# Optimization experiments

Hardware: AMD Instinct MI355X
Metric: run time of the kernel (lower is better)

Reference implementation:

```python
"""Hybrid bidirectional encoder trunk (4 layers) applied to two request groups with shared weights.

Inputs:
  x_prompt (BATCH, SEQ, D_MODEL), x_sample (DEC_BATCH, DEC_SEQ, D_MODEL)
  mem_prompt (BATCH, 256, D_MODEL), mem_sample (DEC_BATCH, 256, D_MODEL)
  weights (see setup_inputs)
Outputs: (y_prompt (BATCH, SEQ, D_MODEL), y_sample (DEC_BATCH, DEC_SEQ, D_MODEL))

Layer i: token mixer (i mod 2): 0 = bidirectional S5 diagonal SSM + GLU, 1 = windowed GQA
(+-128 tokens, rotary, per-head sink). In parallel a 4-head cross-attention reads the memory
tokens. One combined input projection feeds both head groups, one output projection merges them.
x <- LN(alpha*x + mix(x)); x <- LN(alpha*x + sqrelu_mlp(x)) (DeepNorm post-norm).
"""
import math
import jax, jax.numpy as jnp
from jax import lax

D_MODEL = 2048
BATCH = 8
SEQ = 4096
DEPTH = 4
DEC_BATCH = 4
DEC_SEQ = 4096

N_MIXERS = 2
MIX_WIDTH = 3 * D_MODEL // 4
MEM_WIDTH = D_MODEL // 4
HEAD_DIM = 128
N_Q_HEADS = MIX_WIDTH // HEAD_DIM
N_KV_HEADS = 4
GQA_GROUP = N_Q_HEADS // N_KV_HEADS
KV_WIDTH = N_KV_HEADS * HEAD_DIM
WINDOW = 128
BLOCK = 128
ROPE_THETA = 10000.0
N_MEM = 256
N_MEM_HEADS = 4
MEM_HEAD_DIM = MEM_WIDTH // N_MEM_HEADS
SSM_GROUP = 16
SSM_GROUPS = MIX_WIDTH // SSM_GROUP
SSM_STATE = 64
SSM_CHUNK = 128
D_FF = 4 * D_MODEL
ALPHA = (2 * DEPTH) ** 0.25
BETA = (8 * DEPTH) ** -0.25
N_SSM_LAYERS = (DEPTH + 1) // 2
N_ATTN_LAYERS = DEPTH // 2
LN_EPS = 1e-5


def layer_norm(x, g, b):
    xf = x.astype(jnp.float32)
    mu = xf.mean(-1, keepdims=True)
    var = jnp.mean(jnp.square(xf - mu), -1, keepdims=True)
    return ((xf - mu) * lax.rsqrt(var + LN_EPS) * g.astype(jnp.float32) + b.astype(jnp.float32)).astype(x.dtype)


def _ssm_combine(left, right):
    a_l, b_l = left
    a_r, b_r = right
    return a_r * a_l, a_r * b_l + b_r


def s5_scan(u, lam_re, lam_im, log_dt, b_re, b_im, c_re, c_im):
    bsz, L = u.shape[0], u.shape[1]
    f32 = jnp.float32
    lam = lax.complex(lam_re.astype(f32), lam_im.astype(f32))
    dt = jnp.exp(log_dt.astype(f32))[:, None]
    lam_bar = jnp.exp(lam * dt)
    b_bar = ((lam_bar - 1.0) / lam)[..., None] * lax.complex(b_re.astype(f32), b_im.astype(f32))
    cmat = lax.complex(c_re.astype(f32), c_im.astype(f32))
    n_chunks = L // SSM_CHUNK
    uc = u.astype(f32).reshape(bsz, n_chunks, SSM_CHUNK, SSM_GROUPS, SSM_GROUP).swapaxes(0, 1)

    def step(carry, u_blk):
        bu = jnp.einsum('gpc,btgc->btgp', b_bar, u_blk)
        a = jnp.broadcast_to(lam_bar, bu.shape)
        a_cum, h = lax.associative_scan(_ssm_combine, (a, bu), axis=1)
        h = h + a_cum * carry[:, None]
        y = jnp.einsum('gcp,btgp->btgc', cmat, h).real
        return h[:, -1], y

    carry0 = jnp.zeros((bsz, SSM_GROUPS, SSM_STATE), jnp.complex64)
    _, ys = lax.scan(step, carry0, uc)
    return ys.swapaxes(0, 1).reshape(bsz, L, SSM_GROUPS, SSM_GROUP)


def s5_mixer(u, lam_re, lam_im, log_dt, b_re, b_im, c_re, c_im, d_skip, w_glu):
    bsz, L, _ = u.shape
    ug = u.reshape(bsz, L, SSM_GROUPS, SSM_GROUP)
    y_f = s5_scan(ug, lam_re[0], lam_im[0], log_dt[0], b_re[0], b_im[0], c_re[0], c_im[0])
    y_b = jnp.flip(s5_scan(jnp.flip(ug, 1), lam_re[1], lam_im[1], log_dt[1],
                           b_re[1], b_im[1], c_re[1], c_im[1]), 1)
    y = (y_f + y_b).reshape(bsz, L, MIX_WIDTH) + d_skip.astype(jnp.float32) * u.astype(jnp.float32)
    z = jax.nn.gelu(y).astype(u.dtype)
    a, g = jnp.split(z @ w_glu, 2, axis=-1)
    return a * jax.nn.sigmoid(g)


def rope_tables(L):
    inv_freq = ROPE_THETA ** (-jnp.arange(0, HEAD_DIM, 2, dtype=jnp.float32) / HEAD_DIM)
    ang = jnp.arange(L, dtype=jnp.float32)[:, None] * inv_freq[None, :]
    return jnp.cos(ang), jnp.sin(ang)


def apply_rope(x, cos, sin):
    x1, x2 = jnp.split(x.astype(jnp.float32), 2, axis=-1)
    c = cos[None, :, None, :]
    s = sin[None, :, None, :]
    return jnp.concatenate([x1 * c - x2 * s, x2 * c + x1 * s], axis=-1).astype(x.dtype)


def windowed_gqa(q, k, v, sink):
    bsz, L = q.shape[0], q.shape[1]
    nb = L // BLOCK
    qb = q.reshape(bsz, nb, BLOCK, N_KV_HEADS, GQA_GROUP, HEAD_DIM)

    def band(t):
        tb = t.reshape(bsz, nb, BLOCK, N_KV_HEADS, HEAD_DIM)
        tp = jnp.pad(tb, ((0, 0), (1, 1), (0, 0), (0, 0), (0, 0)))
        return jnp.concatenate([tp[:, :-2], tp[:, 1:-1], tp[:, 2:]], axis=2)

    kb, vb = band(k), band(v)
    s = jnp.einsum('bnqhgd,bnkhd->bnhgqk', qb, kb, preferred_element_type=jnp.float32) * (HEAD_DIM ** -0.5)
    qpos = jnp.arange(L).reshape(nb, BLOCK)
    kpos = (jnp.arange(nb)[:, None] - 1) * BLOCK + jnp.arange(3 * BLOCK)[None, :]
    rel = kpos[:, None, :] - qpos[:, :, None]
    valid = (jnp.abs(rel) <= WINDOW) & (kpos[:, None, :] >= 0) & (kpos[:, None, :] < L)
    s = jnp.where(valid[None, :, None, None], s, -1e30)
    sk = sink.astype(jnp.float32).reshape(N_KV_HEADS, GQA_GROUP)[None, None, :, :, None, None]
    m = jnp.maximum(s.max(-1, keepdims=True), sk)
    p = jnp.exp(s - m)
    p = p / (p.sum(-1, keepdims=True) + jnp.exp(sk - m))
    o = jnp.einsum('bnhgqk,bnkhd->bnqhgd', p.astype(v.dtype), vb)
    return o.reshape(bsz, L, N_Q_HEADS * HEAD_DIM)


def memory_attention(qm, mem, w_mem_kv):
    bsz, L = qm.shape[0], qm.shape[1]
    q = qm.reshape(bsz, L, N_MEM_HEADS, MEM_HEAD_DIM)
    k, v = jnp.split(mem @ w_mem_kv, 2, axis=-1)
    k = k.reshape(bsz, N_MEM, N_MEM_HEADS, MEM_HEAD_DIM)
    v = v.reshape(bsz, N_MEM, N_MEM_HEADS, MEM_HEAD_DIM)
    s = jnp.einsum('bqhd,bkhd->bhqk', q, k, preferred_element_type=jnp.float32) * (MEM_HEAD_DIM ** -0.5)
    p = jax.nn.softmax(s, axis=-1)
    o = jnp.einsum('bhqk,bkhd->bqhd', p.astype(v.dtype), v)
    return o.reshape(bsz, L, MEM_WIDTH)


def trunk(x, mem, ssm_w_in, ssm_lam_re, ssm_lam_im, ssm_log_dt, ssm_b_re, ssm_b_im,
          ssm_c_re, ssm_c_im, ssm_d, ssm_w_glu, attn_w_in, attn_sink, w_mem_kv, w_out,
          ln1_g, ln1_b, w_ff1, w_ff2, ln2_g, ln2_b):
    L = x.shape[1]
    cos, sin = rope_tables(L)
    bsz = x.shape[0]
    for i in range(DEPTH):
        j = i // N_MIXERS
        if i % N_MIXERS == 0:
            proj = x @ ssm_w_in[j]
            u, qm = proj[..., :MIX_WIDTH], proj[..., MIX_WIDTH:]
            y_mix = s5_mixer(u, ssm_lam_re[j], ssm_lam_im[j], ssm_log_dt[j], ssm_b_re[j], ssm_b_im[j],
                             ssm_c_re[j], ssm_c_im[j], ssm_d[j], ssm_w_glu[j])
        else:
            proj = x @ attn_w_in[j]
            q = proj[..., :MIX_WIDTH].reshape(bsz, L, N_Q_HEADS, HEAD_DIM)
            k = proj[..., MIX_WIDTH:MIX_WIDTH + KV_WIDTH].reshape(bsz, L, N_KV_HEADS, HEAD_DIM)
            v = proj[..., MIX_WIDTH + KV_WIDTH:MIX_WIDTH + 2 * KV_WIDTH].reshape(bsz, L, N_KV_HEADS, HEAD_DIM)
            qm = proj[..., MIX_WIDTH + 2 * KV_WIDTH:]
            y_mix = windowed_gqa(apply_rope(q, cos, sin), apply_rope(k, cos, sin), v, attn_sink[j])
        y_mem = memory_attention(qm, mem, w_mem_kv[i])
        mix = jnp.concatenate([y_mix.astype(x.dtype), y_mem.astype(x.dtype)], axis=-1) @ w_out[i]
        x = layer_norm(ALPHA * x + mix, ln1_g[i], ln1_b[i])
        h = jnp.square(jax.nn.relu(x @ w_ff1[i]))
        x = layer_norm(ALPHA * x + h @ w_ff2[i], ln2_g[i], ln2_b[i])
    return x


def setup_inputs(seed: int = 0) -> dict:
    key = jax.random.key(seed)
    ks = iter(jax.random.split(key, 32))
    f32 = jnp.float32

    def nrm(shape, scale):
        return jax.random.normal(next(ks), shape, f32) * scale

    nS, nA, G, P, C = N_SSM_LAYERS, N_ATTN_LAYERS, SSM_GROUPS, SSM_STATE, SSM_GROUP
    inp = {}
    inp['x_prompt'] = nrm((BATCH, SEQ, D_MODEL), 1.0)
    inp['x_sample'] = nrm((DEC_BATCH, DEC_SEQ, D_MODEL), 1.0)
    inp['mem_prompt'] = nrm((BATCH, N_MEM, D_MODEL), 1.0)
    inp['mem_sample'] = nrm((DEC_BATCH, N_MEM, D_MODEL), 1.0)
    inp['ssm_w_in'] = nrm((nS, D_MODEL, MIX_WIDTH + MEM_WIDTH), D_MODEL ** -0.5)
    inp['ssm_lam_re'] = -0.5 + nrm((nS, 2, G, P), 0.01)
    inp['ssm_lam_im'] = jnp.broadcast_to(jnp.pi * jnp.arange(P, dtype=f32), (nS, 2, G, P)) + nrm((nS, 2, G, P), 0.01)
    inp['ssm_log_dt'] = jax.random.uniform(next(ks), (nS, 2, G), f32, math.log(1e-3), math.log(1e-1))
    inp['ssm_b_re'] = nrm((nS, 2, G, P, C), (2 * C) ** -0.5)
    inp['ssm_b_im'] = nrm((nS, 2, G, P, C), (2 * C) ** -0.5)
    inp['ssm_c_re'] = nrm((nS, 2, G, C, P), (2 * P) ** -0.5)
    inp['ssm_c_im'] = nrm((nS, 2, G, C, P), (2 * P) ** -0.5)
    inp['ssm_d'] = nrm((nS, MIX_WIDTH), 1.0)
    inp['ssm_w_glu'] = nrm((nS, MIX_WIDTH, 2 * MIX_WIDTH), MIX_WIDTH ** -0.5)
    inp['attn_w_in'] = nrm((nA, D_MODEL, MIX_WIDTH + 2 * KV_WIDTH + MEM_WIDTH), D_MODEL ** -0.5)
    inp['attn_sink'] = nrm((nA, N_Q_HEADS), 0.5)
    inp['w_mem_kv'] = nrm((DEPTH, D_MODEL, 2 * MEM_WIDTH), D_MODEL ** -0.5)
    inp['w_out'] = nrm((DEPTH, D_MODEL, D_MODEL), BETA * D_MODEL ** -0.5)
    inp['ln1_g'] = 1.0 + nrm((DEPTH, D_MODEL), 0.02)
    inp['ln1_b'] = nrm((DEPTH, D_MODEL), 0.02)
    inp['w_ff1'] = nrm((DEPTH, D_MODEL, D_FF), D_MODEL ** -0.5)
    inp['w_ff2'] = nrm((DEPTH, D_FF, D_MODEL), BETA * D_FF ** -0.5)
    inp['ln2_g'] = 1.0 + nrm((DEPTH, D_MODEL), 0.02)
    inp['ln2_b'] = nrm((DEPTH, D_MODEL), 0.02)
    return inp


def reference(x_prompt, x_sample, mem_prompt, mem_sample, ssm_w_in, ssm_lam_re, ssm_lam_im, ssm_log_dt,
              ssm_b_re, ssm_b_im, ssm_c_re, ssm_c_im, ssm_d, ssm_w_glu, attn_w_in, attn_sink, w_mem_kv,
              w_out, ln1_g, ln1_b, w_ff1, w_ff2, ln2_g, ln2_b):
    y_prompt = trunk(x_prompt, mem_prompt, ssm_w_in, ssm_lam_re, ssm_lam_im, ssm_log_dt, ssm_b_re, ssm_b_im,
                     ssm_c_re, ssm_c_im, ssm_d, ssm_w_glu, attn_w_in, attn_sink, w_mem_kv, w_out,
                     ln1_g, ln1_b, w_ff1, w_ff2, ln2_g, ln2_b)
    y_sample = trunk(x_sample, mem_sample, ssm_w_in, ssm_lam_re, ssm_lam_im, ssm_log_dt, ssm_b_re, ssm_b_im,
                     ssm_c_re, ssm_c_im, ssm_d, ssm_w_glu, attn_w_in, attn_sink, w_mem_kv, w_out,
                     ln1_g, ln1_b, w_ff1, w_ff2, ln2_g, ln2_b)
    return (y_prompt, y_sample)
```

## Files before the change

kernel.hip:

```cpp
#include <hip/hip_runtime.h>
#include <cstdio>
#include <cstdint>

#ifndef MK_MULTI
#define MK_MULTI 0
#endif

#define GAS __attribute__((address_space(1)))
#define LAS __attribute__((address_space(3)))
typedef unsigned short bf16_t;
typedef short bf16x8 __attribute__((ext_vector_type(8)));
typedef float f32x4 __attribute__((ext_vector_type(4)));
typedef float f32x2 __attribute__((ext_vector_type(2)));
typedef unsigned u32x4 __attribute__((ext_vector_type(4)));
typedef unsigned u32x2 __attribute__((ext_vector_type(2)));
typedef int i32x4 __attribute__((ext_vector_type(4)));

constexpr int DM = 2048, NBATCH = 12, SEQ = 4096, MTOK = NBATCH * SEQ;
constexpr int MROWS_PROMPT = 8 * SEQ;
constexpr int MIXW = 1536, MEMW = 512, HD = 128, NQH = 12, NKVH = 4, KVW = 512, NMEM = 256;
constexpr int SSG = 96, SSP = 64, SSC = 16, DFF = 8192;
constexpr int NMEMROWS = NBATCH * NMEM;
constexpr float ALPHA = 1.6817928305074290f;
constexpr float LN_EPS = 1e-5f;
constexpr int NWAVES = 8;

constexpr size_t MiB = 1u << 20;
constexpr size_t WS_CTL = 0, CTL_ZERO_BYTES = 3 * MiB;
constexpr size_t WS_STATS = 1 * MiB;
constexpr size_t WS_PART = 3 * MiB;
constexpr size_t WS_CSBW = 2 * MiB;
constexpr size_t WS_ROPE = 6 * MiB;
constexpr size_t WS_POW = 8 * MiB;
constexpr size_t WS_BBAR = 12 * MiB;
constexpr size_t WS_KT = 16 * MiB;
constexpr size_t WS_MEMKV = 24 * MiB;
constexpr size_t WS_WIN = 48 * MiB;
constexpr size_t WS_WGLU = 60 * MiB;
constexpr size_t WS_WOUT = 69 * MiB;
constexpr size_t WS_WFF1 = 77 * MiB;
constexpr size_t WS_WFF2 = 109 * MiB;
constexpr size_t WS_SWG = 141 * MiB;
constexpr size_t WS_SWY = 153 * MiB;
constexpr size_t WS_XB = 177 * MiB;
constexpr size_t WS_R1 = 369 * MiB;
constexpr size_t WS_END = 993 * MiB;
constexpr size_t R1_UH = 0;
constexpr size_t R1_G = 288 * MiB;
constexpr size_t R1_Z = 432 * MiB;
constexpr size_t R1_QM = 576 * MiB;
constexpr size_t R1_CONCAT = 0;
constexpr size_t R1_Q = 192 * MiB;
constexpr size_t R1_K = 336 * MiB;
constexpr size_t R1_V = 384 * MiB;
#ifndef NSPLIT
#define NSPLIT 2
#endif
constexpr size_t R1_H = 0;
constexpr size_t R1_MEMB = 0;
constexpr size_t R1_WMKV = 16 * MiB;
constexpr int CW_BAR = 4096;

constexpr int RING_BYTES = 131072;
constexpr int LDSCTL_OFF = RING_BYTES, MISC_OFF = LDSCTL_OFF + 320;
constexpr int LDS_BYTES = 163840;
constexpr int FOLD_SLOT_OFF = LDSCTL_OFF + 9216;

#define LDS_WAIT() asm volatile("s_waitcnt lgkmcnt(0)" ::: "memory")
#define VM_WAIT() asm volatile("s_waitcnt vmcnt(0)" ::: "memory")
__device__ __forceinline__ unsigned f2bf(float f) { unsigned u = __builtin_bit_cast(unsigned, f); return (u + 0x7fffu + ((u >> 16) & 1u)) >> 16; }
__device__ __forceinline__ unsigned pk2(float lo, float hi) { return f2bf(lo) | (f2bf(hi) << 16); }
__device__ __forceinline__ float bf2f(unsigned short b) { return __builtin_bit_cast(float, ((unsigned)b) << 16); }
__device__ __forceinline__ float bflo(unsigned w) { return __builtin_bit_cast(float, w << 16); }
__device__ __forceinline__ float bfhi(unsigned w) { return __builtin_bit_cast(float, w & 0xffff0000u); }

namespace pg8 {
constexpr int BM = 256, BK = 64, HALF = 128, HTB = HALF * BK * 2, NXCD = 8, WGM = 4;
__host__ __device__ __forceinline__ int lds_byte(int r, int c) { const int st = (r >> 4) * 2 + (c >> 5), rr = r & 15, cc = c & 31, ob = rr * 64 + cc * 2; return st * 1024 + (ob ^ (((ob >> 9) & 1) << 5)); }
__host__ __device__ __forceinline__ void stage_rc(int b, int& R, int& C) { const int st = b / 1024, sb = b % 1024, swz = sb ^ (((sb >> 9) & 1) << 5); R = (st >> 1) * 16 + swz / 64; C = (st & 1) * 32 + (swz % 64) / 2; }
__host__ __device__ __forceinline__ int perm32(int rho) { const int n = rho >> 4, i = rho & 15; return 8 * (i >> 2) + 4 * n + (i & 3); }

struct Unit { int pm, pn; };
struct GemmPlain {
    const bf16_t* A; const bf16_t* Bt; int K, lda;
    __device__ __forceinline__ const char* a_tile(const Unit& u) const { return (const char*)(A + (size_t)u.pm * BM * lda); }
    __device__ __forceinline__ const char* b_tile(const Unit& u) const { return (const char*)(Bt + (size_t)u.pn * BM * K); }
};
struct GemmSsm {
    const bf16_t* A; const bf16_t* Bt; int K, lda;
    __device__ __forceinline__ const char* a_tile(const Unit& u) const { return (const char*)(A + (size_t)(u.pm * SSG + u.pn) * 256 * 512); }
    __device__ __forceinline__ const char* b_tile(const Unit& u) const { return (const char*)(Bt + (size_t)u.pn * 256 * K); }
};
struct StaticOrder {
    int nM, nN, nwg, G, c;
    __device__ void init(int M, int N, int G_, int c_) { nM = M / BM; nN = N / BM; nwg = nM * nN; G = G_; c = c_; }
    __device__ bool next(int i, Unit& u) const {
        const long L = (long)i * G + c; if (L >= nwg) return false;
        int wgid = (int)L; { const int q = nwg / NXCD, r = nwg % NXCD, xcd = wgid % NXCD, off = wgid / NXCD; wgid = (xcd < r ? xcd * (q + 1) : r * (q + 1) + (xcd - r) * q) + off; }
        const int nig = WGM * nN, gid = wgid / nig, fm = gid * WGM, gsz = (nM - fm) < WGM ? (nM - fm) : WGM;
        u.pm = fm + ((wgid % nig) % gsz); u.pn = (wgid % nig) / gsz; return true;
    }
    __device__ __forceinline__ void a_ready(const Unit&) const {}
    __device__ __forceinline__ void done(const Unit&) const {}
};
struct SsmOrder {
    int G, c;
    __device__ bool next(int i, Unit& u) const { const int L = i * G + c; if (L >= NBATCH * SSG) return false; u.pm = L % NBATCH; u.pn = L / NBATCH; return true; }
    __device__ __forceinline__ void a_ready(const Unit&) const {}
    __device__ __forceinline__ void done(const Unit&) const {}
};
typedef __bf16 bf16x2_t __attribute__((ext_vector_type(2)));
__device__ __forceinline__ unsigned cvt_pk_bf16(float lo, float hi) { const f32x2 v = {lo, hi}; return __builtin_bit_cast(unsigned, __builtin_convertvector(v, bf16x2_t)); }

#ifndef RELAX
#define RELAX 0
#endif
template <class E, class = void> struct EpiPre { static constexpr bool v = false; };
template <class E> struct EpiPre<E, decltype((void)E::PRE)> { static constexpr bool v = E::PRE; };
#ifndef STAGGER
#define STAGGER 0
#endif
#ifndef SPLITST
#define SPLITST 0
#endif
template <class Epi, class GM, class Sched, int PROBE = 0>
__device__ __forceinline__ void gemm_phase(LAS unsigned char* lds, int wave, const GM g, const Sched& S, const Epi& E) {
    int lane_; asm volatile("v_mbcnt_lo_u32_b32 %0, -1, 0\n\tv_mbcnt_hi_u32_b32 %0, -1, %0" : "=v"(lane_));
    const int wid = wave, lane = lane_, tid = wid * 64 + lane, wr = wid >> 2, wc = wid & 3, fr = lane & 15, fq = lane >> 4;
    const int K = g.K, nt = K / BK;
    unsigned voffA[2], voffB[2];
#pragma unroll
    for (int i = 0; i < 2; ++i) { int R, C; stage_rc(tid * 16 + i * 8192, R, C); const int Rb = Epi::PERM ? ((R & ~31) + perm32(R & 31)) : R;
        voffA[i] = (unsigned)(R * g.lda + C) * 2u; voffB[i] = (unsigned)(Rb * K + C) * 2u; }
    const size_t kstep = (size_t)(BK * 2);
    const size_t hstepA = (size_t)HALF * g.lda * 2, hstepB = (size_t)HALF * K * 2;
    const unsigned ldsw = (unsigned)wid * 1024u;
    const int aoff = lds_byte(wr * 64 + fr, fq * 8), boff = lds_byte(wc * 32 + fr, fq * 8);
#define PG8_SA(b, h) (((b) * 2 + (h)) * HTB)
#define PG8_SB(b, h) ((4 + (b) * 2 + (h)) * HTB)
#define PG8_STAGE(bufoff, gbase, voff) do { if (PROBE < 2 || (PROBE == 4 && (bufoff) >= 4 * HTB) || (PROBE == 5 && (bufoff) < 4 * HTB)) _Pragma("unroll") for (int _i = 0; _i < 2; ++_i) \
        __builtin_amdgcn_global_load_lds((const unsigned*)((const char*)(gbase) + (voff)[_i]), (LAS unsigned*)(lds + (bufoff) + ldsw + _i * 8192), 16, 0, 0); } while (0)
#define PG8_LDA(dst, b, h) do { _Pragma("unroll") for (int m = 0; m < 4; ++m) _Pragma("unroll") for (int k = 0; k < 2; ++k) dst[m][k] = *(const LAS bf16x8*)(lds + PG8_SA(b, h) + aoff + m * 2048 + k * 1024); } while (0)
#define PG8_LDB(dst, b, h) do { _Pragma("unroll") for (int n = 0; n < 2; ++n) _Pragma("unroll") for (int k = 0; k < 2; ++k) dst[n][k] = *(const LAS bf16x8*)(lds + PG8_SB(b, h) + boff + n * 2048 + k * 1024); } while (0)
#define PG8_MMA(ai, bj, At, Bt) do { __builtin_amdgcn_s_setprio(1); _Pragma("unroll") for (int m = 0; m < 4; ++m) _Pragma("unroll") for (int n = 0; n < 2; ++n) _Pragma("unroll") for (int k = 0; k < 2; ++k) \
        acc[ai][bj][m][n] = __builtin_amdgcn_mfma_f32_16x16x32_bf16(Bt[n][k], At[m][k], acc[ai][bj][m][n], 0, 0, 0); __builtin_amdgcn_s_setprio(0); } while (0)
#define PG8_WAIT_V(n) asm volatile("s_waitcnt vmcnt(" #n ")" ::: "memory")
#define PG8_WAIT_L(n) asm volatile("s_waitcnt lgkmcnt(" #n ")" ::: "memory")
#define PG8_BAR __builtin_amdgcn_s_barrier()
#define PG8_SCHED __builtin_amdgcn_sched_barrier(0)
    Unit cur, nxt; int ui = 0;
    if (!S.next(0, cur)) return;
    f32x4 acc[2][2][4][2];
#pragma unroll
    for (int a = 0; a < 2; ++a)
#pragma unroll
        for (int b = 0; b < 2; ++b)
#pragma unroll
            for (int m = 0; m < 4; ++m)
#pragma unroll
                for (int n = 0; n < 2; ++n) acc[a][b][m][n] = (f32x4){0.f, 0.f, 0.f, 0.f};
    bf16x8 At[4][2], B0[2][2], B1[2][2];
    const char* cA = g.a_tile(cur); const char* cB = g.b_tile(cur);
    S.a_ready(cur);
    if (STAGGER > 0) { const int grp = (blockIdx.x >> 3) & 7; for (int i = 0; i < grp; ++i) __builtin_amdgcn_s_sleep(STAGGER); }
    PG8_STAGE(PG8_SB(0, 0), cB, voffB); PG8_STAGE(PG8_SB(0, 1), cB + hstepB, voffB); PG8_STAGE(PG8_SA(0, 0), cA, voffA); PG8_STAGE(PG8_SA(0, 1), cA + hstepA, voffA);
    PG8_STAGE(PG8_SB(1, 0), cB + kstep, voffB); PG8_STAGE(PG8_SA(1, 0), cA + kstep, voffA); PG8_STAGE(PG8_SB(1, 1), cB + hstepB + kstep, voffB);
    if (wr == 1) PG8_BAR;
    PG8_WAIT_V(6); PG8_BAR;
    PG8_BAR;
    for (;;) {
        const bool has_next = S.next(ui + 1, nxt);
        const char* nA = has_next ? g.a_tile(nxt) : cA; const char* nB = has_next ? g.b_tile(nxt) : cB;
        if constexpr (EpiPre<Epi>::v) E.prefetch(lds, cur, ui & 1, wid, lane);
#define PG8_TRIP(W12) do { \
            const bool last = (t == nt - 2); \
            const char* a1 = cA + (size_t)(t + 1) * kstep; \
            const char* a2 = last ? nA : cA + (size_t)(t + 2) * kstep; const char* b2 = last ? nB : cB + (size_t)(t + 2) * kstep; \
            const char* a3 = a2 + kstep; const char* b3 = b2 + kstep; \
            if (last && has_next) S.a_ready(nxt); \
            PG8_LDB(B0, 0, 0); PG8_LDB(B1, 0, 1); PG8_SCHED; PG8_LDA(At, 0, 0); PG8_STAGE(PG8_SA(1, 1), a1 + hstepA, voffA); \
            W12; PG8_WAIT_L(0); PG8_BAR; PG8_MMA(0, 0, At, B0); PG8_MMA(0, 1, At, B1); PG8_BAR; PG8_SCHED; \
            PG8_LDA(At, 0, 1); PG8_STAGE(PG8_SB(0, 0), b2, voffB); PG8_STAGE(PG8_SB(0, 1), b2 + hstepB, voffB); if (!SPLITST) PG8_STAGE(PG8_SA(0, 0), a2, voffA); \
            if (SPLITST) PG8_WAIT_V(6); else { W12; } PG8_WAIT_L(0); PG8_BAR; if (SPLITST) { PG8_STAGE(PG8_SA(0, 0), a2, voffA); PG8_SCHED; } PG8_MMA(1, 0, At, B0); PG8_MMA(1, 1, At, B1); PG8_BAR; PG8_SCHED; \
            PG8_LDB(B0, 1, 0); PG8_LDB(B1, 1, 1); PG8_SCHED; PG8_LDA(At, 1, 0); PG8_STAGE(PG8_SA(0, 1), a2 + hstepA, voffA); \
            PG8_WAIT_V(8); PG8_WAIT_L(0); PG8_BAR; PG8_MMA(0, 0, At, B0); PG8_MMA(0, 1, At, B1); PG8_BAR; PG8_SCHED; \
            PG8_LDA(At, 1, 1); PG8_STAGE(PG8_SB(1, 0), b3, voffB); PG8_STAGE(PG8_SB(1, 1), b3 + hstepB, voffB); if (!SPLITST) PG8_STAGE(PG8_SA(1, 0), a3, voffA); \
            if (SPLITST) PG8_WAIT_V(6); else PG8_WAIT_V(8); PG8_WAIT_L(0); PG8_BAR; if (SPLITST) { PG8_STAGE(PG8_SA(1, 0), a3, voffA); PG8_SCHED; } PG8_MMA(1, 0, At, B0); PG8_MMA(1, 1, At, B1); PG8_BAR; PG8_SCHED; \
        } while (0)
#define PG8_W12_16 asm volatile("s_waitcnt vmcnt(24)\n\ts_cmp_lg_u32 %0, 0\n\ts_cbranch_scc1 1f\n\ts_waitcnt vmcnt(8)\n1:" :: "s"(relax) : "scc", "memory")
#define PG8_W12_32 asm volatile("s_waitcnt vmcnt(40)\n\ts_cmp_lg_u32 %0, 0\n\ts_cbranch_scc1 1f\n\ts_waitcnt vmcnt(8)\n1:" :: "s"(relax) : "scc", "memory")
        for (int t = 0; t < nt; t += 2) {
            const int relax = __builtin_amdgcn_readfirstlane((RELAX && Epi::NST > 0 && ui > 0 && t == 0) ? 1 : 0);
            if constexpr (!RELAX || Epi::NST < 16) { PG8_TRIP(PG8_WAIT_V(8)); } else if constexpr (Epi::NST >= 32) { PG8_TRIP(PG8_W12_32); } else { PG8_TRIP(PG8_W12_16); }
        }
#undef PG8_TRIP
#undef PG8_W12_16
#undef PG8_W12_32
        if (wr == 0) PG8_BAR;
        if (PROBE >= 1) {
#pragma unroll
            for (int a = 0; a < 2; ++a)
#pragma unroll
                for (int b = 0; b < 2; ++b)
#pragma unroll
                    for (int m = 0; m < 4; ++m)
#pragma unroll
                        for (int n = 0; n < 2; ++n) asm volatile("" :: "v"(acc[a][b][m][n]));
        } else
        { int fr_ = fr, fq_ = fq; asm volatile("" : "+v"(fr_), "+v"(fq_)); if constexpr (EpiPre<Epi>::v) E.run(acc, cur, wr, wc, fr_, fq_, lds + FOLD_SLOT_OFF + (ui & 1) * 4096); else E(acc, cur, wr, wc, fr_, fq_); }
        S.done(cur);
        if (!has_next) break;
#pragma unroll
        for (int a = 0; a < 2; ++a)
#pragma unroll
            for (int b = 0; b < 2; ++b)
#pragma unroll
                for (int m = 0; m < 4; ++m)
#pragma unroll
                    for (int n = 0; n < 2; ++n) acc[a][b][m][n] = (f32x4){0.f, 0.f, 0.f, 0.f};
        cur = nxt; cA = nA; cB = nB; ++ui;
        if (wr == 1) PG8_BAR;
    }
    PG8_WAIT_V(0);
    PG8_BAR;
#undef PG8_SA
#undef PG8_SB
#undef PG8_STAGE
#undef PG8_LDA
#undef PG8_LDB
#undef PG8_MMA
#undef PG8_WAIT_V
#undef PG8_WAIT_L
#undef PG8_BAR
#undef PG8_SCHED
}

typedef const f32x4 (&AccRef)[2][2][4][2];
#define EPI_ROWS_BEGIN _Pragma("unroll") for (int ai = 0; ai < 2; ++ai) _Pragma("unroll") for (int m = 0; m < 4; ++m) { const int r = u.pm * BM + ai * HALF + wr * 64 + m * 16 + fr;
#define EPI_ROWS_END }
__device__ __forceinline__ u32x4 pack8(f32x4 v0, f32x4 v1) { u32x4 w; w.x = cvt_pk_bf16(v0[0], v0[1]); w.y = cvt_pk_bf16(v0[2], v0[3]); w.z = cvt_pk_bf16(v1[0], v1[1]); w.w = cvt_pk_bf16(v1[2], v1[3]); return w; }

struct Fold { const float* st; const float* cs; const float* bw; };
__device__ __forceinline__ void row_stats(const float* st, int r, float& mu, float& rs) { const f32x2 sq = *(const f32x2*)(st + 2 * (size_t)r); mu = sq.x; rs = sq.y; }
struct EpiPlainBf16 {
    static constexpr bool PERM = true; static constexpr int NST = 16;
    bf16_t* O; int ldc;
    __device__ __forceinline__ void operator()(AccRef acc, const Unit& u, int wr, int wc, int fr, int fq) const {
        const int c0 = u.pn * BM + wc * 32 + 8 * fq;
        EPI_ROWS_BEGIN  bf16_t* rowp = O + (size_t)r * ldc + c0;
#pragma unroll
            for (int bj = 0; bj < 2; ++bj) *(u32x4*)(rowp + bj * HALF) = pack8(acc[ai][bj][m][0], acc[ai][bj][m][1]);  EPI_ROWS_END
    }
};
#define FOLD_COLS() f32x4 csv[2][2], bwv[2][2]; if (FOLD) { _Pragma("unroll") for (int bj = 0; bj < 2; ++bj) _Pragma("unroll") for (int n = 0; n < 2; ++n) { \
        const i32x4 ci_ = *(const i32x4*)(fo.cs + cfull + bj * HALF + 4 * n), bi_ = *(const i32x4*)(fo.bw + cfull + bj * HALF + 4 * n); \
        csv[bj][n] = __builtin_convertvector(ci_, f32x4) * 5.9604644775390625e-08f; bwv[bj][n] = __builtin_convertvector(bi_, f32x4) * 5.9604644775390625e-08f; } } \
    f32x2 stv[2][4]; if (FOLD) { _Pragma("unroll") for (int ai = 0; ai < 2; ++ai) _Pragma("unroll") for (int m = 0; m < 4; ++m) stv[ai][m] = *(const f32x2*)(fo.st + 2 * (size_t)(u.pm * BM + ai * HALF + wr * 64 + m * 16 + fr)); }
#define FOLD_ROW() const float mu = FOLD ? stv[ai][m].x : 0.f, rs = FOLD ? stv[ai][m].y : 1.f;
#define FOLD_COLS_LDS() f32x4 csv[2][2], bwv[2][2]; f32x2 stv[2][4]; if (FOLD) { _Pragma("unroll") for (int bj = 0; bj < 2; ++bj) _Pragma("unroll") for (int n = 0; n < 2; ++n) { \
        const i32x4 ci_ = *(const LAS i32x4*)(slot + (cl + bj * HALF + 4 * n) * 4), bi_ = *(const LAS i32x4*)(slot + 1024 + (cl + bj * HALF + 4 * n) * 4); \
        csv[bj][n] = __builtin_convertvector(ci_, f32x4) * 5.9604644775390625e-08f; bwv[bj][n] = __builtin_convertvector(bi_, f32x4) * 5.9604644775390625e-08f; } \
        _Pragma("unroll") for (int ai = 0; ai < 2; ++ai) _Pragma("unroll") for (int m = 0; m < 4; ++m) stv[ai][m] = *(const LAS f32x2*)(slot + 2048 + (ai * HALF + wr * 64 + m * 16 + fr) * 8); }
#define FOLD_COLS_LDS_F() f32x4 csv[2][2], bwv[2][2]; f32x2 stv[2][4]; if (FOLD) { _Pragma("unroll") for (int bj = 0; bj < 2; ++bj) _Pragma("unroll") for (int n = 0; n < 2; ++n) { \
        csv[bj][n] = *(const LAS f32x4*)(slot + (cl + bj * HALF + 4 * n) * 4); bwv[bj][n] = *(const LAS f32x4*)(slot + 1024 + (cl + bj * HALF + 4 * n) * 4); } \
        _Pragma("unroll") for (int ai = 0; ai < 2; ++ai) _Pragma("unroll") for (int m = 0; m < 4; ++m) stv[ai][m] = *(const LAS f32x2*)(slot + 2048 + (ai * HALF + wr * 64 + m * 16 + fr) * 8); }
#define FOLD_PREFETCH() static constexpr bool PRE = FOLD; \
    __device__ __forceinline__ void prefetch(LAS unsigned char* lds, const Unit& u, int par, int wid, int lane) const { \
        if (wid < 4) { const char* src = wid == 0 ? (const char*)(fo.cs + u.pn * BM) : wid == 1 ? (const char*)(fo.bw + u.pn * BM) : (const char*)(fo.st + 2 * (size_t)(u.pm * BM + (wid - 2) * HALF)); \
            __builtin_amdgcn_global_load_lds((const unsigned*)(src + lane * 16), (LAS unsigned*)(lds + FOLD_SLOT_OFF + par * 4096 + wid * 1024), 16, 0, 0); } }
#define FOLDV(bj, n) (FOLD ? (acc[ai][bj][m][n] - csv[bj][n] * mu) * rs + bwv[bj][n] : acc[ai][bj][m][n])
template <bool FOLD> struct EpiInSsm {
    static constexpr bool PERM = true; static constexpr int NST = 16;
    bf16_t* UH; bf16_t* QM; Fold fo;
    FOLD_PREFETCH()
    __device__ __forceinline__ void operator()(AccRef acc, const Unit& u, int wr, int wc, int fr, int fq) const { run(acc, u, wr, wc, fr, fq, nullptr); }
    __device__ __forceinline__ void run(AccRef acc, const Unit& u, int wr, int wc, int fr, int fq, const LAS unsigned char* slot) const {
        const int cl = wc * 32 + 8 * fq; const bool isu = u.pn < 6;
        FOLD_COLS_LDS()
        const int ou = ((((u.pm >> 4) * SSG + u.pn * 16 + wc * 2 + (fq >> 1)) * 256 + (u.pm & 15) * 16 + wr * 4) * 512 + fr * 16 + 8 * (fq & 1));
        const int oq = (u.pm * BM + wr * 64 + fr) * MEMW + (u.pn * BM + wc * 32 + 8 * fq - MIXW);
        char* const obase = isu ? (char*)UH : (char*)QM; const unsigned bo = 2u * (unsigned)(isu ? ou : oq);
        const unsigned sm = isu ? 1024u : 16384u, sai = isu ? 8192u : 131072u, sbj = isu ? 2097152u : 256u;
        EPI_ROWS_BEGIN  (void)r; FOLD_ROW()
#pragma unroll
            for (int bj = 0; bj < 2; ++bj) *(u32x4*)(obase + (bo + ai * sai + m * sm + bj * sbj)) = pack8(FOLDV(bj, 0), FOLDV(bj, 1));  EPI_ROWS_END
    }
};
template <bool FOLD> struct EpiInAttn {
    static constexpr bool PERM = true; static constexpr int NST = 16;
    unsigned char* r1; const float* rope; Fold fo;
    FOLD_PREFETCH()
    __device__ __forceinline__ void operator()(AccRef acc, const Unit& u, int wr, int wc, int fr, int fq) const { run(acc, u, wr, wc, fr, fq, nullptr); }
    __device__ __forceinline__ void run(AccRef acc, const Unit& u, int wr, int wc, int fr, int fq, const LAS unsigned char* slot) const {
        const int ct = u.pn * BM + wc * 32 + 8 * fq, cl = wc * 32 + 8 * fq; const bool ro = u.pn < 8;
        const size_t boff = R1_Q + (size_t)(u.pn >= 6) * (R1_K - R1_Q) + (size_t)(u.pn >= 8) * (R1_V - R1_K) + (size_t)(u.pn >= 10) * (R1_QM - R1_V);
        bf16_t* base = (bf16_t*)(r1 + boff); const int ld = u.pn < 6 ? MIXW : KVW;
        const int c0 = ct - (u.pn >= 6) * MIXW - (u.pn >= 8) * KVW - (u.pn >= 10) * KVW;
        const int i0 = 16 * wc + 4 * fq;
        FOLD_COLS_LDS()
#ifndef RP_DIST
#define RP_DIST 2
#endif
        f32x4 rc0[8], rc1[8];
#define RP_LOAD(s) do { const int pos_ = (u.pm * BM + ((s) >> 2) * HALF + wr * 64 + ((s) & 3) * 16 + fr) & 4095; rc0[s] = *(const f32x4*)(rope + (size_t)(pos_ * 64 + i0) * 2); rc1[s] = *(const f32x4*)(rope + (size_t)(pos_ * 64 + i0) * 2 + 4); } while (0)
#pragma unroll
        for (int s = 0; s < RP_DIST; ++s) RP_LOAD(s);
        EPI_ROWS_BEGIN  if (ai * 4 + m + RP_DIST < 8) RP_LOAD(ai * 4 + m + RP_DIST);
            f32x4 cs0 = rc0[ai * 4 + m], cs1 = rc1[ai * 4 + m];
            if (!ro) { cs0 = (f32x4){1.f, 0.f, 1.f, 0.f}; cs1 = cs0; }
            bf16_t* rowp = base + (size_t)r * ld + c0; FOLD_ROW()
#pragma unroll
            for (int bj = 0; bj < 2; ++bj) { const f32x4 v0 = FOLDV(bj, 0), v1 = FOLDV(bj, 1); f32x4 o0, o1;
                o0[0] = v0[0] * cs0[0] - v0[1] * cs0[1]; o0[1] = v0[1] * cs0[0] + v0[0] * cs0[1]; o0[2] = v0[2] * cs0[2] - v0[3] * cs0[3]; o0[3] = v0[3] * cs0[2] + v0[2] * cs0[3];
                o1[0] = v1[0] * cs1[0] - v1[1] * cs1[1]; o1[1] = v1[1] * cs1[0] + v1[0] * cs1[1]; o1[2] = v1[2] * cs1[2] - v1[3] * cs1[3]; o1[3] = v1[3] * cs1[2] + v1[2] * cs1[3];
                *(u32x4*)(rowp + bj * HALF) = pack8(o0, o1); }  EPI_ROWS_END
#undef RP_LOAD
    }
};
struct EpiG1 {
    static constexpr bool PERM = true; static constexpr int NST = 16;
    bf16_t* G;
    __device__ __forceinline__ void operator()(AccRef acc, const Unit& u, int wr, int wc, int fr, int fq) const {
        char* base = (char*)(G + (size_t)(u.pm * SSG + u.pn) * 65536); const unsigned bo = 2u * (unsigned)((wr * 64 + fr) * 256 + wc * 32 + 8 * fq);
#pragma unroll
        for (int ai = 0; ai < 2; ++ai)
#pragma unroll
            for (int m = 0; m < 4; ++m)
#pragma unroll
                for (int bj = 0; bj < 2; ++bj) *(u32x4*)(base + (bo + 2u * (unsigned)((ai * HALF + m * 16) * 256 + bj * HALF))) = pack8(acc[ai][bj][m][0], acc[ai][bj][m][1]);
    }
};
__device__ __forceinline__ f32x4 gelu_tanh4(f32x4 x) {
    const f32x4 t = x * (x * x * (-2.885390081777927f * 0.7978845608028654f * 0.044715f) + (-2.885390081777927f * 0.7978845608028654f));
    f32x4 r;
#pragma unroll
    for (int j = 0; j < 4; ++j) r[j] = __builtin_amdgcn_rcpf(1.0f + __builtin_amdgcn_exp2f(t[j]));
    return x * r;
}
struct EpiG2 {
    static constexpr bool PERM = true; static constexpr int NST = 16;
    bf16_t* Z;
    __device__ __forceinline__ void operator()(AccRef acc, const Unit& u, int wr, int wc, int fr, int fq) const {
        const int c0 = wc * 32 + 8 * fq;
#pragma unroll
        for (int ai = 0; ai < 2; ++ai)
#pragma unroll
            for (int m = 0; m < 4; ++m) { const int kk = ai * HALF + wr * 64 + m * 16 + fr;
#pragma unroll
                for (int bj = 0; bj < 2; ++bj) { const int c = c0 + bj * HALF; f32x4 v0 = acc[ai][bj][m][0], v1 = acc[ai][bj][m][1];
                    v0 = gelu_tanh4(v0); v1 = gelu_tanh4(v1);
                    bf16_t* p = Z + (size_t)(u.pm * SEQ + kk * 16 + (c >> 4)) * MIXW + u.pn * 16 + (c & 15);
                    *(u32x4*)p = pack8(v0, v1); } }
    }
};
struct EpiGlu {
    static constexpr bool PERM = true; static constexpr int NST = 16;
    bf16_t* O;
    __device__ __forceinline__ void operator()(AccRef acc, const Unit& u, int wr, int wc, int fr, int fq) const {
        const int c0 = u.pn * BM + wc * 32 + 8 * fq;
        EPI_ROWS_BEGIN  bf16_t* rowp = O + (size_t)r * DM;
#pragma unroll
            for (int bj = 0; bj < 2; ++bj) { const int q4 = (c0 + bj * HALF) >> 1; const f32x4 a = acc[ai][bj][m][0], gt = acc[ai][bj][m][1]; float o[4];
#pragma unroll
                for (int j = 0; j < 4; ++j) o[j] = a[j] * __builtin_amdgcn_rcpf(1.0f + __builtin_amdgcn_exp2f(-1.4426950408889634f * gt[j]));
                u32x2 w; w.x = cvt_pk_bf16(o[0], o[1]); w.y = cvt_pk_bf16(o[2], o[3]); *(u32x2*)(rowp + q4) = w; }  EPI_ROWS_END
    }
};
template <int MODE> struct EpiResidB {
    static constexpr bool PERM = true; static constexpr int NST = 16;
    const float* xa; const float* xb2; int split; const float* stp; const float* gam; const float* bet;
    bf16_t* vb; float* part; int row_off; LAS unsigned char* lds;
    static constexpr bool PRE = MODE == 1;
    __device__ __forceinline__ void prefetch(LAS unsigned char* lds_, const Unit& u, int par, int wid, int lane) const {
        if (wid < 4) { const char* src = wid == 0 ? (const char*)(gam + u.pn * BM) : wid == 1 ? (const char*)(bet + u.pn * BM) : (const char*)(stp + 2 * (size_t)(u.pm * BM + row_off + (wid - 2) * HALF));
            __builtin_amdgcn_global_load_lds((const unsigned*)(src + lane * 16), (LAS unsigned*)(lds_ + FOLD_SLOT_OFF + par * 4096 + wid * 1024), 16, 0, 0); } }
    __device__ __forceinline__ void operator()(AccRef acc, const Unit& u, int wr, int wc, int fr, int fq) const { run(acc, u, wr, wc, fr, fq, nullptr); }
    __device__ __forceinline__ void run(AccRef acc, const Unit& u, int wr, int wc, int fr, int fq, const LAS unsigned char* slot) const {
        const int c0 = u.pn * BM + wc * 32 + 8 * fq, cl = wc * 32 + 8 * fq;
        LAS f32x2* P = (LAS f32x2*)(lds + LDSCTL_OFF + 1024);
        f32x4 gv[2][2], bv[2][2];
        if (MODE == 1) {
#pragma unroll
            for (int bj = 0; bj < 2; ++bj)
#pragma unroll
                for (int n = 0; n < 2; ++n) { gv[bj][n] = *(const LAS f32x4*)(slot + (cl + bj * HALF + 4 * n) * 4); bv[bj][n] = *(const LAS f32x4*)(slot + 1024 + (cl + bj * HALF + 4 * n) * 4); } }
#ifndef RB_DIST
#define RB_DIST 8
#endif
        constexpr int DIST = MODE == 1 ? RB_DIST : 4;
        const int row0 = u.pm * BM + row_off;
        const char* xbase = MODE == 1 ? (const char*)vb : (row0 < split ? (const char*)xa : (const char*)(xb2 - (size_t)split * DM));
        const unsigned eo = (unsigned)((row0 + wr * 64 + fr) * DM + c0);
#define RB_EO(s) (eo + (unsigned)((((s) >> 3) * HALF + (((s) >> 1) & 3) * 16) * DM + ((s) & 1) * HALF))
#define RB_LOAD(s) do { if (MODE == 1) wq[s] = *(const u32x4*)(xbase + 2 * RB_EO(s)); else { xq0[s] = *(const f32x4*)(xbase + 4 * RB_EO(s)); xq1[s] = *(const f32x4*)(xbase + 4 * RB_EO(s) + 16); } } while (0)
        u32x4 wq[16]; f32x4 xq0[16], xq1[16];
#pragma unroll
        for (int s = 0; s < DIST; ++s) RB_LOAD(s);
        float s1 = 0.f, s2 = 0.f;
#pragma unroll
        for (int s = 0; s < 16; ++s) { const int ai = s >> 3, m = (s >> 1) & 3, bj = s & 1;
            if (s + DIST < 16) RB_LOAD(s + DIST);
            f32x2 st_ = {0.f, 1.f}; if (MODE == 1) st_ = *(const LAS f32x2*)(slot + 2048 + (ai * HALF + wr * 64 + m * 16 + fr) * 8);
            const float rs = st_.y, nmr = -st_.x * rs;
            f32x4 x0, x1;
            if (MODE == 1) { const u32x4 w = wq[s];
                x0 = (f32x4){bflo(w.x), bfhi(w.x), bflo(w.y), bfhi(w.y)}; x1 = (f32x4){bflo(w.z), bfhi(w.z), bflo(w.w), bfhi(w.w)};
                x0 = (x0 * rs + nmr) * gv[bj][0] + bv[bj][0]; x1 = (x1 * rs + nmr) * gv[bj][1] + bv[bj][1]; }
            else { x0 = xq0[s]; x1 = xq1[s]; }
            const f32x4 v0 = x0 * ALPHA + acc[ai][bj][m][0], v1 = x1 * ALPHA + acc[ai][bj][m][1];
            *(u32x4*)((char*)vb + 2 * RB_EO(s)) = pack8(v0, v1);
            { const f32x4 q = v0 + v1, q2 = v0 * v0 + v1 * v1; s1 += (q[0] + q[1]) + (q[2] + q[3]); s2 += (q2[0] + q2[1]) + (q2[2] + q2[3]); }
            if (bj == 1) { s1 += __shfl_xor(s1, 16); s1 += __shfl_xor(s1, 32); s2 += __shfl_xor(s2, 16); s2 += __shfl_xor(s2, 32);
                if (fq == 0) P[(ai * HALF + wr * 64 + m * 16 + fr) * 4 + wc] = (f32x2){s1, s2};
                s1 = 0.f; s2 = 0.f; } }
#undef RB_EO
#undef RB_LOAD
        asm volatile("s_waitcnt lgkmcnt(0)" ::: "memory"); __builtin_amdgcn_s_barrier(); asm volatile("" ::: "memory");
        if (wr == 0) { const int rl = wc * 64 + fq * 16 + fr; const f32x4 p01 = *(const LAS f32x4*)(P + rl * 4), p23 = *(const LAS f32x4*)(P + rl * 4 + 2);
            *(f32x2*)(part + ((size_t)(u.pm * BM + row_off + rl) * 8 + u.pn) * 2) = (f32x2){(p01[0] + p01[2]) + (p23[0] + p23[2]), (p01[1] + p01[3]) + (p23[1] + p23[3])}; }
    }
};
template <bool FOLD> struct EpiSqReluT {
    static constexpr bool PERM = true; static constexpr int NST = 16;
    bf16_t* O; int ldc; Fold fo;
    FOLD_PREFETCH()
    __device__ __forceinline__ void operator()(AccRef acc, const Unit& u, int wr, int wc, int fr, int fq) const { run(acc, u, wr, wc, fr, fq, nullptr); }
    __device__ __forceinline__ void run(AccRef acc, const Unit& u, int wr, int wc, int fr, int fq, const LAS unsigned char* slot) const {
        const int c0 = u.pn * BM + wc * 32 + 8 * fq, cl = wc * 32 + 8 * fq;
        FOLD_COLS_LDS_F()
        const unsigned bo = 2u * (unsigned)((u.pm * BM + wr * 64 + fr) * ldc + c0);
        EPI_ROWS_BEGIN  (void)r; FOLD_ROW()
#pragma unroll
            for (int bj = 0; bj < 2; ++bj) { f32x4 v0 = FOLDV(bj, 0), v1 = FOLDV(bj, 1);
#pragma unroll
                for (int j = 0; j < 4; ++j) { const float a = fmaxf(v0[j], 0.f), b = fmaxf(v1[j], 0.f); v0[j] = a * a; v1[j] = b * b; }
                *(u32x4*)((char*)O + (bo + 2u * (unsigned)((ai * HALF + m * 16) * ldc + bj * HALF))) = pack8(v0, v1); }  EPI_ROWS_END
    }
};
typedef EpiSqReluT<true> EpiSqRelu;
}

#define XB_TMO      128
#define XB_XCNT(j)  (256  + 64 * (j))
#define XB_XSUB(j)  (1280 + 64 * (j))
#define XB_XGEN(j)  (2304 + 64 * (j))
#define XB_TOP      3328
#define XB_TOPGEN   3392
#define XCD_BAR_WORDS 3456
#define XB_SPIN_CAP (1u << 22)
__device__ __forceinline__ unsigned xb_ld(unsigned* p)              { return __hip_atomic_load(p, __ATOMIC_RELAXED, __HIP_MEMORY_SCOPE_AGENT); }
__device__ __forceinline__ unsigned xb_add(unsigned* p, unsigned v) { return __hip_atomic_fetch_add(p, v, __ATOMIC_RELAXED, __HIP_MEMORY_SCOPE_AGENT); }
__device__ __forceinline__ unsigned xb_xcc_id() { return (unsigned)__builtin_amdgcn_s_getreg((3 << 11) | 20) & 0xFu; }
#define XB_SPIN(cond, bar) do { unsigned _sp = 0; while (cond) { __builtin_amdgcn_s_sleep(1); \
    if ((++_sp & 255u) == 0u) { if (xb_ld(&(bar)[XB_TMO])) break; if (_sp > XB_SPIN_CAP) { atomicAdd(&(bar)[XB_TMO], 1u); break; } } } } while (0)
struct XcdBarrier { unsigned* bar; unsigned x; volatile LAS unsigned* st; };
__device__ __forceinline__ XcdBarrier xcd_barrier_post(unsigned* bar, volatile LAS unsigned* st, bool leader) {
    XcdBarrier b; b.bar = bar; b.x = xb_xcc_id(); b.st = st;
    if (leader) (void)xb_add(&bar[XB_XCNT(b.x)], 1u);
    return b;
}
__device__ __forceinline__ void xcd_barrier_complete(unsigned* bar, unsigned x, unsigned& nloc, unsigned& nx) {
    const unsigned G = gridDim.x * gridDim.y * gridDim.z;
    unsigned sum, cnt, mine, sp = 0u;
    for (;;) {
        sum = 0u; cnt = 0u; mine = 0u;
#pragma unroll
        for (unsigned j = 0; j < 16; ++j) { const unsigned c = xb_ld(&bar[XB_XCNT(j)]); sum += c; cnt += (c > 0u) ? 1u : 0u; mine = (j == x) ? c : mine; }
        if (sum == G) break;
        __builtin_amdgcn_s_sleep(1);
        if ((++sp & 255u) == 0u) { if (xb_ld(&bar[XB_TMO])) break; if (sp > XB_SPIN_CAP) { atomicAdd(&bar[XB_TMO], 1u); break; } }
    }
    nloc = mine > 0u ? mine : 1u; nx = cnt > 0u ? cnt : 1u;
}
__device__ __forceinline__ void xcd_barrier(const XcdBarrier& b, bool leader) {
    asm volatile("s_waitcnt vmcnt(0)" ::: "memory");
    __syncthreads();
    if (leader) {
        unsigned* bar = b.bar;
        __builtin_amdgcn_s_waitcnt(0);
        unsigned nloc = b.st[0], nx = b.st[1];
        if (nloc == 0u) { xcd_barrier_complete(bar, b.x, nloc, nx); b.st[0] = nloc; b.st[1] = nx; }
        const unsigned old = xb_add(&bar[XB_XSUB(b.x)], 1u);
        const unsigned gen = old / nloc;
        if (old + 1u == (gen + 1u) * nloc) {
            __builtin_amdgcn_fence(__ATOMIC_RELEASE, "agent");
            asm volatile("s_waitcnt vmcnt(0)" ::: "memory");
            const unsigned og = xb_add(&bar[XB_TOP], 1u);
            const unsigned tg = og / nx;
            if (og + 1u == (tg + 1u) * nx) xb_add(&bar[XB_TOPGEN], 1u);
            else XB_SPIN(xb_ld(&bar[XB_TOPGEN]) == tg, bar);
            __builtin_amdgcn_fence(__ATOMIC_ACQUIRE, "agent");
            xb_add(&bar[XB_XGEN(b.x)], 1u);
            asm volatile("s_waitcnt vmcnt(0)" ::: "memory");
        } else {
            XB_SPIN(xb_ld(&bar[XB_XGEN(b.x)]) == gen, bar);
            __builtin_amdgcn_fence(__ATOMIC_ACQUIRE, "agent");
            asm volatile("s_waitcnt vmcnt(0)" ::: "memory");
        }
    }
    __syncthreads();
}

#define GB_CNT(g) (4096 + 64 * (g))
#define GB_GEN(g) (4608 + 64 * (g))
#define GB_FLAG   5120
__device__ __forceinline__ void group_barrier(unsigned* bar, bool leader) {
    asm volatile("s_waitcnt vmcnt(0)" ::: "memory");
    __syncthreads();
    if (leader) {
        const unsigned g = blockIdx.x & 7u, n = (gridDim.x + 7u - g) / 8u;
        const unsigned old = xb_add(&bar[GB_CNT(g)], 1u);
        const unsigned gen = old / n;
        if (old + 1u == (gen + 1u) * n) xb_add(&bar[GB_GEN(g)], 1u);
        else XB_SPIN(xb_ld(&bar[GB_GEN(g)]) == gen, bar);
        __builtin_amdgcn_fence(__ATOMIC_ACQUIRE, "agent");
        asm volatile("s_waitcnt vmcnt(0)" ::: "memory");
    }
    __syncthreads();
}

struct Args { const float* in[24]; float* out; unsigned char* ws; int lin_lo, lin_hi; };
typedef const __attribute__((address_space(4))) Args* CAP;
struct Frame {
    LAS unsigned char* lds; int tid, lane, wave, G, gw, NGW;
};
__device__ __forceinline__ int lane_id_opaque() { int l; asm volatile("v_mbcnt_lo_u32_b32 %0, -1, 0\n\tv_mbcnt_hi_u32_b32 %0, -1, %0" : "=v"(l)); return l; }
__device__ __forceinline__ float wave_sum(float v) {
#pragma unroll
    for (int o = 1; o < 64; o <<= 1) v += __shfl_xor(v, o);
    return v;
}
__device__ __forceinline__ void sincos_d(double x, double& s, double& c) {
    const double TWO_PI = 6.283185307179586476925286766559;
    const double n = __builtin_rint(x * (1.0 / TWO_PI)); const double r = x - n * TWO_PI, r2 = r * r;
    double ts = 1.0, tc = 1.0, ss = 1.0, cc = 1.0;
#pragma unroll 1
    for (int k = 1; k <= 14; ++k) { tc *= -r2 / (double)((2 * k - 1) * (2 * k)); ts *= -r2 / (double)((2 * k) * (2 * k + 1)); cc += tc; ss += ts; }
    s = ss * r; c = cc;
}

template <class RowMap>
__device__ __forceinline__ void transpose_item(const float* W, int K, int N, bf16_t* WT, const RowMap& rm, LAS float* scr, int item, int lane,
                                               const float* gam = nullptr, const float* bet = nullptr, float* cs = nullptr, float* bw = nullptr) {
    const int nblk = N / 32, kb = item / nblk, nb = item % nblk, k0 = 64 * kb, n0 = 32 * nb;
    const int r = lane >> 3, c4 = 4 * (lane & 7);
    f32x4 w[8];
#pragma unroll
    for (int i = 0; i < 8; ++i) w[i] = *(const f32x4*)(W + (size_t)(k0 + 8 * i + r) * N + n0 + c4);
    if (gam) {
        float gk[8], bk[8];
#pragma unroll
        for (int i = 0; i < 8; ++i) { gk[i] = gam[k0 + 8 * i + r]; bk[i] = bet[k0 + 8 * i + r]; }
        f32x4 acs = {0.f, 0.f, 0.f, 0.f}, abw = {0.f, 0.f, 0.f, 0.f};
#pragma unroll
        for (int i = 0; i < 8; ++i) { const int kk = 8 * i + r;
#pragma unroll
            for (int e = 0; e < 4; ++e) { const float gw = bf2f((unsigned short)f2bf(gk[i] * w[i][e])); scr[kk * 33 + c4 + e] = gw; acs[e] += gw; abw[e] += bk[i] * w[i][e]; } }
#pragma unroll
        for (int e = 0; e < 4; ++e) {
#pragma unroll
            for (int o = 8; o < 64; o <<= 1) { acs[e] += __shfl_xor(acs[e], o); abw[e] += __shfl_xor(abw[e], o); } }
        if (lane < 8) {
#pragma unroll
            for (int e = 0; e < 4; ++e) { const int rn = rm(n0 + c4 + e);
                __hip_atomic_fetch_add((int*)cs + rn, (int)rintf(acs[e] * 16777216.f), __ATOMIC_RELAXED, __HIP_MEMORY_SCOPE_AGENT); __hip_atomic_fetch_add((int*)bw + rn, (int)rintf(abw[e] * 16777216.f), __ATOMIC_RELAXED, __HIP_MEMORY_SCOPE_AGENT); } }
    } else {
#pragma unroll
        for (int i = 0; i < 8; ++i)
#pragma unroll
            for (int e = 0; e < 4; ++e) scr[(8 * i + r) * 33 + c4 + e] = w[i][e];
    }
    LDS_WAIT(); asm volatile("" ::: "memory");
    const int c = lane & 7;
#pragma unroll
    for (int j = 0; j < 4; ++j) { const int n = (lane >> 3) + 8 * j; const LAS float* s = scr + (8 * c) * 33 + n;
        u32x4 o; o.x = pk2(s[0 * 33], s[1 * 33]); o.y = pk2(s[2 * 33], s[3 * 33]); o.z = pk2(s[4 * 33], s[5 * 33]); o.w = pk2(s[6 * 33], s[7 * 33]);
        *(u32x4*)(WT + (size_t)rm(n0 + n) * K + k0 + 8 * c) = o; }
    LDS_WAIT(); asm volatile("" ::: "memory");
}
struct RowIdent { int off; __device__ __forceinline__ int operator()(int n) const { return n + off; } };
struct RowRope { __device__ __forceinline__ int operator()(int n) const { if (n >= MIXW + KVW) return n; const int d = n & 127, base = n - d; return base + (d < 64 ? 2 * d : 2 * (d - 64) + 1); } };
struct RowGlu { __device__ __forceinline__ int operator()(int n) const { const int e = n >= MIXW ? 1 : 0, cc = n - e * MIXW; return 8 * (cc >> 2) + 4 * e + (cc & 3); } };

__device__ __forceinline__ void cvt_rows(const Frame& F, const float* src, bf16_t* dst, size_t n8) {
    const size_t st = (size_t)F.G * 512;
    for (size_t i = (size_t)blockIdx.x * 512 + F.tid; i < n8; i += 4 * st) {
        f32x4 a[4], b[4];
#pragma unroll
        for (int u = 0; u < 4; ++u) { const size_t k = i + u * st < n8 ? i + u * st : i; a[u] = *(const f32x4*)(src + k * 8); b[u] = *(const f32x4*)(src + k * 8 + 4); }
#pragma unroll
        for (int u = 0; u < 4; ++u) if (i + u * st < n8) { u32x4 o; o.x = pk2(a[u][0], a[u][1]); o.y = pk2(a[u][2], a[u][3]); o.z = pk2(b[u][0], b[u][1]); o.w = pk2(b[u][2], b[u][3]);
            *(u32x4*)(dst + (i + u * st) * 8) = o; }
    }
}

__device__ __forceinline__ void phase_pr0(const Frame& F, CAP a) {
    unsigned char* ws = a->ws;
    bf16_t* XB = (bf16_t*)(ws + WS_XB);
    cvt_rows(F, a->in[0], XB, (size_t)MROWS_PROMPT * DM / 8);
    cvt_rows(F, a->in[1], XB + (size_t)MROWS_PROMPT * DM, (size_t)(MTOK - MROWS_PROMPT) * DM / 8);
    bf16_t* MEMB = (bf16_t*)(ws + WS_R1 + R1_MEMB);
    cvt_rows(F, a->in[2], MEMB, (size_t)8 * NMEM * DM / 8);
    cvt_rows(F, a->in[3], MEMB + (size_t)8 * NMEM * DM, (size_t)4 * NMEM * DM / 8);
    LAS float* scr = (LAS float*)(F.lds + F.wave * 16384);
    constexpr int I_MKV = (DM / 64) * (1024 / 32);
    for (int it = F.gw; it < 4 * I_MKV; it += F.NGW) { const int l = it / I_MKV, r = it % I_MKV;
        transpose_item(a->in[16] + (size_t)l * DM * 1024, DM, 1024, (bf16_t*)(ws + WS_R1 + R1_WMKV), RowIdent{l * 1024}, scr, r, F.lane); }
    float* rope = (float*)(ws + WS_ROPE);
    for (int i = blockIdx.x * 512 + F.tid; i < SEQ * 64; i += F.G * 512) { const int pos = i >> 6, f = i & 63;
        double inv = 1.0; const double rr = 0.86596432336006535;
        for (int k = 0; k < f; ++k) inv *= rr;
        double s, c; sincos_d((double)pos * inv, s, c); rope[2 * i] = (float)c; rope[2 * i + 1] = (float)s; }
    f32x2* POW = (f32x2*)(ws + WS_POW); f32x2* BBAR = (f32x2*)(ws + WS_BBAR);
    for (int i = blockIdx.x * 512 + F.tid; i < 2 * 2 * SSG * SSP; i += F.G * 512) {
        const int p = i & 63, gdj = i >> 6;
        const double lr = (double)a->in[5][i], li = (double)a->in[6][i];
        const double dt = (double)__expf(a->in[7][gdj]) ;
        double er; { const double x = lr * dt; double t = 1.0; er = 1.0;
#pragma unroll 1
            for (int k = 1; k <= 12; ++k) { t *= x / (double)k; er += t; } }
        double s1, c1; sincos_d(li * dt, s1, c1);
        const double br = er * c1, bi = er * s1;
        double pr = 1.0, pi_ = 0.0;
        for (int e = 0; e <= 16; ++e) { POW[(size_t)i * 17 + e] = (f32x2){(float)pr, (float)pi_}; const double nr = pr * br - pi_ * bi, ni = pr * bi + pi_ * br; pr = nr; pi_ = ni; }
        const double nr_ = br - 1.0, ni_ = bi, den = lr * lr + li * li; const double cr = (nr_ * lr + ni_ * li) / den, ci = (ni_ * lr - nr_ * li) / den;
        f32x4 brv[4], biv[4];
#pragma unroll
        for (int q = 0; q < 4; ++q) { brv[q] = *(const f32x4*)(a->in[8] + (size_t)i * 16 + 4 * q); biv[q] = *(const f32x4*)(a->in[9] + (size_t)i * 16 + 4 * q); }
#pragma unroll
        for (int c = 0; c < SSC; ++c) { const double b_r = (double)brv[c >> 2][c & 3], b_i = (double)biv[c >> 2][c & 3];
            BBAR[(size_t)i * 16 + c] = (f32x2){(float)(cr * b_r - ci * b_i), (float)(cr * b_i + ci * b_r)}; }
    }
}
__device__ __forceinline__ void phase_kt(const Frame& F, CAP a) {
    const f32x2* POW = (const f32x2*)(a->ws + WS_POW); const f32x2* BBAR = (const f32x2*)(a->ws + WS_BBAR); float* KT = (float*)(a->ws + WS_KT);
    for (int i = blockIdx.x * 512 + F.tid; i < 2 * 2 * SSG * 16 * 256; i += F.G * 512) {
        const int cp = i & 15, c = (i >> 4) & 15, tau = (i >> 8) & 15, gdj = i >> 12;
        const float* cre = a->in[10] + ((size_t)gdj * 16 + c) * 64; const float* cim = a->in[11] + ((size_t)gdj * 16 + c) * 64;
        float s = 0.f;
        for (int p = 0; p < SSP; ++p) { const f32x2 pw = POW[((size_t)gdj * 64 + p) * 17 + tau], bb = BBAR[((size_t)gdj * 64 + p) * 16 + cp];
            const float wr_ = pw.x * bb.x - pw.y * bb.y, wi_ = pw.x * bb.y + pw.y * bb.x;
            s += cre[p] * wr_ - cim[p] * wi_; }
        KT[i] = s;
    }
}
__device__ __forceinline__ void phase_wconv(const Frame& F, CAP a, int layer) {
    unsigned char* ws = a->ws; const int j = layer >> 1; const bool attn = layer & 1;
    LAS float* scr = (LAS float*)(F.lds + F.wave * 16384);
    float* csbw = (float*)(ws + WS_CSBW) + (size_t)layer * 32768;
    const int NIN = attn ? 3072 : 2048;
    const int I_IN = (DM / 64) * (NIN / 32), I_GLU = attn ? 0 : (MIXW / 64) * (3072 / 32), I_OUT = (DM / 64) * (DM / 32), I_F1 = (DM / 64) * (DFF / 32), I_F2 = (DFF / 64) * (DM / 32);
    const int NIT = I_IN + I_GLU + I_OUT + I_F1 + I_F2;
    for (int it = F.gw; it < NIT; it += F.NGW) {
        int r = it;
        if (r < I_IN) { const float* gp = layer > 0 ? a->in[22] + (size_t)(layer - 1) * DM : nullptr; const float* bp = layer > 0 ? a->in[23] + (size_t)(layer - 1) * DM : nullptr;
                        if (attn) transpose_item(a->in[14] + (size_t)j * DM * 3072, DM, 3072, (bf16_t*)(ws + WS_WIN), RowRope{}, scr, r, F.lane, gp, bp, csbw + 0, csbw + 8192);
                        else transpose_item(a->in[4] + (size_t)j * DM * DM, DM, DM, (bf16_t*)(ws + WS_WIN), RowIdent{0}, scr, r, F.lane, gp, bp, csbw + 0, csbw + 8192); continue; } r -= I_IN;
        if (r < I_GLU) { transpose_item(a->in[13] + (size_t)j * MIXW * 3072, MIXW, 3072, (bf16_t*)(ws + WS_WGLU), RowGlu{}, scr, r, F.lane); continue; } r -= I_GLU;
        if (r < I_OUT) { transpose_item(a->in[17] + (size_t)layer * DM * DM, DM, DM, (bf16_t*)(ws + WS_WOUT), RowIdent{0}, scr, r, F.lane); continue; } r -= I_OUT;
        if (r < I_F1) { transpose_item(a->in[20] + (size_t)layer * DM * DFF, DM, DFF, (bf16_t*)(ws + WS_WFF1), RowIdent{0}, scr, r, F.lane, a->in[18] + (size_t)layer * DM, a->in[19] + (size_t)layer * DM, csbw + 16384, csbw + 24576); continue; } r -= I_F1;
        transpose_item(a->in[21] + (size_t)layer * DFF * DM, DFF, DM, (bf16_t*)(ws + WS_WFF2), RowIdent{0}, scr, r, F.lane);
    }
    if (!attn) {
        const f32x2* POW = (const f32x2*)(ws + WS_POW) + (size_t)j * 2 * SSG * SSP * 17; const f32x2* BBAR = (const f32x2*)(ws + WS_BBAR) + (size_t)j * 2 * SSG * SSP * 16;
        const float* KT = (const float*)(ws + WS_KT) + (size_t)j * 2 * SSG * 4096;
        const float* CRE = a->in[10] + (size_t)j * 2 * SSG * 1024; const float* CIM = a->in[11] + (size_t)j * 2 * SSG * 1024; const float* DSK = a->in[12] + (size_t)j * MIXW;
        bf16_t* WG = (bf16_t*)(ws + WS_SWG); bf16_t* WY = (bf16_t*)(ws + WS_SWY);
        const int st = F.G * 512;
        for (int i0 = blockIdx.x * 512 + F.tid; i0 < SSG * 256 * 128; i0 += 4 * st) {
            unsigned o[4];
#pragma unroll
            for (int u = 0; u < 4; ++u) { const int i = i0 + u * st < SSG * 256 * 128 ? i0 + u * st : i0;
                const int k2 = (i & 127) * 2, n = (i >> 7) & 255, g = i >> 15; const int dir = n >> 7, comp = n & 1, p = (n & 127) >> 1, s = k2 >> 4, cp = k2 & 15;
                const int e = dir == 0 ? 15 - s : s; const size_t gd = (size_t)(dir * SSG + g) * 64 + p; const f32x2 pw = POW[gd * 17 + e];
                float v[2];
#pragma unroll
                for (int q = 0; q < 2; ++q) { const f32x2 bb = BBAR[gd * 16 + cp + q]; v[q] = comp == 0 ? pw.x * bb.x - pw.y * bb.y : pw.x * bb.y + pw.y * bb.x; }
                o[u] = pk2(v[0], v[1]); }
#pragma unroll
            for (int u = 0; u < 4; ++u) if (i0 + u * st < SSG * 256 * 128) *(unsigned*)(WG + (size_t)(i0 + u * st) * 2) = o[u];
        }
        for (int i0 = blockIdx.x * 512 + F.tid; i0 < SSG * 256 * 256; i0 += 4 * st) {
            unsigned o[4]; const int k2 = (i0 & 255) * 2;
            if (k2 < 256) { const int s = k2 >> 4, cp = k2 & 15;
#pragma unroll
                for (int u = 0; u < 4; ++u) { const int i = i0 + u * st < SSG * 256 * 256 ? i0 + u * st : i0; const int n = (i >> 8) & 255, g = i >> 16, t = n >> 4, c = n & 15;
                    const int df = t - s > 0 ? t - s : 0, db = s - t > 0 ? s - t : 0;
                    const f32x2 kf = *(const f32x2*)(KT + ((size_t)(0 * SSG + g) * 16 + df) * 256 + c * 16 + cp), kb = *(const f32x2*)(KT + ((size_t)(1 * SSG + g) * 16 + db) * 256 + c * 16 + cp);
                    const float dsk = DSK[g * 16 + c];
                    float v0 = 0.f, v1 = 0.f;
                    if (s <= t) { v0 += kf.x; v1 += kf.y; }
                    if (s >= t) { v0 += kb.x; v1 += kb.y; }
                    if (s == t && cp == c) v0 += dsk;
                    if (s == t && cp + 1 == c) v1 += dsk;
                    o[u] = pk2(v0, v1); }
            } else { const int dir = (k2 - 256) >> 7, p = ((k2 - 256) & 127) >> 1;
#pragma unroll
                for (int u = 0; u < 4; ++u) { const int i = i0 + u * st < SSG * 256 * 256 ? i0 + u * st : i0; const int n = (i >> 8) & 255, g = i >> 16, t = n >> 4, c = n & 15;
                    const int e = dir == 0 ? t + 1 : 16 - t;
                    const f32x2 pw = POW[((size_t)(dir * SSG + g) * 64 + p) * 17 + e]; const size_t ci = ((size_t)(dir * SSG + g) * 16 + c) * 64 + p; const float cr = CRE[ci], cim = CIM[ci];
                    o[u] = pk2(cr * pw.x - cim * pw.y, -(cr * pw.y + cim * pw.x)); }
            }
#pragma unroll
            for (int u = 0; u < 4; ++u) if (i0 + u * st < SSG * 256 * 256) *(unsigned*)(WY + (size_t)(i0 + u * st) * 2) = o[u];
        }
    }
}
__device__ __forceinline__ void phase_scan(const Frame& F, CAP a, int j) {
    unsigned char* ws = a->ws; const char* G = (const char*)(ws + WS_R1 + R1_G); char* UH = (char*)(ws + WS_R1 + R1_UH);
    const f32x2* POW = (const f32x2*)(ws + WS_POW) + (size_t)j * 2 * SSG * SSP * 17;
    for (int it = F.wave; ; it += NWAVES) { const int L = it * F.G + (int)blockIdx.x; if (L >= NBATCH * SSG) break;
        const int bg = (L % NBATCH) * SSG + L / NBATCH;
        const int g = bg % SSG, dir = F.lane >> 5, p0 = 2 * (F.lane & 31);
        const f32x2 la = POW[((size_t)(dir * SSG + g) * 64 + p0) * 17 + 16], lb = POW[((size_t)(dir * SSG + g) * 64 + p0 + 1) * 17 + 16];
        const char* gb = G + (size_t)bg * 131072; char* hb = UH + (size_t)bg * 262144 + 512;
        const int sg = dir == 0 ? 512 : -512, g0 = (dir == 0 ? 0 : 255 * 512) + 8 * F.lane, h0 = (dir == 0 ? 0 : 255 * 1024) + 8 * F.lane;
        float ar = 0.f, ai = 0.f, br = 0.f, bi = 0.f;
        u32x2 wa[16], wb[16];
#define SCAN_LOAD(w, kb) _Pragma("unroll") for (int i = 0; i < 16; ++i) w[i] = *(const u32x2*)(gb + (unsigned)(g0 + ((kb) + i) * sg));
#define SCAN_STEPS(w, kb) _Pragma("unroll") for (int i = 0; i < 16; ++i) { u32x2 o; o.x = pg8::cvt_pk_bf16(ar, ai); o.y = pg8::cvt_pk_bf16(br, bi); *(u32x2*)(hb + (unsigned)(h0 + ((kb) + i) * 2 * sg)) = o; \
            const float nar = la.x * ar - la.y * ai + bflo(w[i].x), nai = la.x * ai + la.y * ar + bfhi(w[i].x), nbr = lb.x * br - lb.y * bi + bflo(w[i].y), nbi = lb.x * bi + lb.y * br + bfhi(w[i].y); \
            ar = nar; ai = nai; br = nbr; bi = nbi; }
        SCAN_LOAD(wa, 0)
#pragma unroll 1
        for (int kb = 0; kb < 256; kb += 32) {
            SCAN_LOAD(wb, kb + 16)
            SCAN_STEPS(wa, kb)
            const int kn = kb + 32 < 256 ? kb + 32 : 240;
            SCAN_LOAD(wa, kn)
            SCAN_STEPS(wb, kb + 16)
        }
#undef SCAN_LOAD
#undef SCAN_STEPS
    }
}
__device__ __forceinline__ void phase_finalize(const Frame& F, const float* part, float* st, float* fx = nullptr) {
    if (fx) for (int i = blockIdx.x * 512 + F.tid; i < 16384; i += F.G * 512) fx[i] = (float)((const int*)fx)[i] * 5.9604644775390625e-08f;
    for (int r = blockIdx.x * 512 + F.tid; r < MTOK; r += F.G * 512) { const f32x4* p = (const f32x4*)(part + (size_t)r * 16); const f32x4 a0 = p[0], a1 = p[1], a2 = p[2], a3 = p[3];
        const float S = ((a0[0] + a0[2]) + (a1[0] + a1[2])) + ((a2[0] + a2[2]) + (a3[0] + a3[2])), Q = ((a0[1] + a0[3]) + (a1[1] + a1[3])) + ((a2[1] + a2[3]) + (a3[1] + a3[3]));
        const float mu = S * (1.0f / DM); *(f32x2*)(st + 2 * (size_t)r) = (f32x2){mu, 1.0f / sqrtf(Q * (1.0f / DM) - mu * mu + LN_EPS)}; }
}
template <class Sched> __device__ __forceinline__ void local_row_stats(const Frame& F, const Sched& S, const float* part, float* st, int row_off) {
    pg8::Unit u; int last = -1;
    for (int i = 0; S.next(i, u); ++i) { if (u.pm == last) continue; last = u.pm;
        if (F.tid < 256) { const int r = row_off + u.pm * 256 + F.tid; const f32x4* p = (const f32x4*)(part + (size_t)r * 16); const f32x4 a0 = p[0], a1 = p[1], a2 = p[2], a3 = p[3];
            const float Sm = ((a0[0] + a0[2]) + (a1[0] + a1[2])) + ((a2[0] + a2[2]) + (a3[0] + a3[2])), Q = ((a0[1] + a0[3]) + (a1[1] + a1[3])) + ((a2[1] + a2[3]) + (a3[1] + a3[3]));
            const float mu = Sm * (1.0f / DM); *(f32x2*)(st + 2 * (size_t)r) = (f32x2){mu, 1.0f / sqrtf(Q * (1.0f / DM) - mu * mu + LN_EPS)}; } }
    asm volatile("s_waitcnt vmcnt(0)" ::: "memory"); __syncthreads(); __builtin_amdgcn_fence(__ATOMIC_ACQUIRE, "agent");
}
__device__ __forceinline__ void cvt_fold(const Frame& F, float* fx) { for (int i = blockIdx.x * 512 + F.tid; i < 16384; i += F.G * 512) fx[i] = (float)((const int*)fx)[i] * 5.9604644775390625e-08f; }
__device__ __forceinline__ void phase_ln_final(const Frame& F, const bf16_t* vb, float* out, const float* gam, const float* bet) {
    u32x4 wn[4];
#pragma unroll
    for (int q = 0; q < 4; ++q) wn[q] = ((const u32x4*)(vb + (size_t)(F.gw < MTOK ? F.gw : 0) * DM) + F.lane)[64 * q];
    for (int m = F.gw; m < MTOK; m += F.NGW) {
        u32x4 wc[4];
#pragma unroll
        for (int q = 0; q < 4; ++q) wc[q] = wn[q];
        { const int mn = m + F.NGW < MTOK ? m + F.NGW : m; const u32x4* vr = (const u32x4*)(vb + (size_t)mn * DM) + F.lane;
#pragma unroll
          for (int q = 0; q < 4; ++q) wn[q] = vr[64 * q]; }
        float v[4][8]; float s = 0.f;
#pragma unroll
        for (int q = 0; q < 4; ++q) { const u32x4 w = wc[q]; v[q][0] = bflo(w.x); v[q][1] = bfhi(w.x); v[q][2] = bflo(w.y); v[q][3] = bfhi(w.y); v[q][4] = bflo(w.z); v[q][5] = bfhi(w.z); v[q][6] = bflo(w.w); v[q][7] = bfhi(w.w);
#pragma unroll
            for (int e = 0; e < 8; ++e) s += v[q][e]; }
        const float mean = wave_sum(s) * (1.f / DM); float s2 = 0.f;
#pragma unroll
        for (int q = 0; q < 4; ++q)
#pragma unroll
            for (int e = 0; e < 8; ++e) { v[q][e] -= mean; s2 += v[q][e] * v[q][e]; }
        const float rstd = 1.f / sqrtf(wave_sum(s2) * (1.f / DM) + LN_EPS);
#pragma unroll
        for (int q = 0; q < 4; ++q) { const int c = (F.lane + 64 * q) * 8; float* o = out + (size_t)m * DM + c;
#pragma unroll
            for (int h = 0; h < 2; ++h) { const f32x4 gv = *(const f32x4*)(gam + c + 4 * h), bv = *(const f32x4*)(bet + c + 4 * h);
                *(f32x4*)(o + 4 * h) = (f32x4){v[q][4 * h] * rstd, v[q][4 * h + 1] * rstd, v[q][4 * h + 2] * rstd, v[q][4 * h + 3] * rstd} * gv + bv; } }
    }
}
namespace att {
typedef short s16x4 __attribute__((ext_vector_type(4)));
typedef float f32x16 __attribute__((ext_vector_type(16)));
constexpr float SCALE = 0.088388347648318440f;
constexpr int KVB = 64;
constexpr int SHM_K = KVB * HD * 2, SHM_V = KVB * HD * 2;
constexpr int OFF_V = 0, OFF_K = 2 * SHM_V, OFF_WS = 2 * SHM_V + 2 * SHM_K, OFF_OST = 0;
#define KSWZ(row, colB) ((row) * 256 + ((colB) ^ (((row) & 7) << 4)))
#define SBAR() __builtin_amdgcn_sched_barrier(0)
__device__ __forceinline__ int crow(int r, int hi) { return (r & 3) + 8 * (r >> 2) + 4 * hi; }
__device__ __forceinline__ unsigned cvtpk(float lo, float hi) { unsigned r; asm volatile("v_cvt_pk_bf16_f32 %0, %1, %2" : "=v"(r) : "v"(lo), "v"(hi)); return r; }
__device__ __forceinline__ void partialSM(f32x16& p0, f32x16& p1, float& m_reg, float& mn, float& alpha) {
  constexpr float C = SCALE * 1.4426950408889634f;
  float pmax = p0[0];
#pragma unroll
  for (int r = 1; r < 16; ++r) pmax = fmaxf(pmax, p0[r]);
#pragma unroll
  for (int r = 0; r < 16; ++r) pmax = fmaxf(pmax, p1[r]);
  { auto rr = __builtin_amdgcn_permlane32_swap(__float_as_uint(pmax), __float_as_uint(pmax), false, false);
    pmax = fmaxf(__uint_as_float(rr[0]), __uint_as_float(rr[1])); }
  if (__all(pmax <= m_reg)) { mn = m_reg; alpha = 1.f; }
  else { mn = fmaxf(m_reg, pmax); alpha = __builtin_amdgcn_exp2f((m_reg - mn) * C); m_reg = mn; }
  const float mnC = -mn * C;
#pragma unroll
  for (int r = 0; r < 16; ++r) p0[r] = __builtin_amdgcn_exp2f(fmaf(p0[r], C, mnC));
#pragma unroll
  for (int r = 0; r < 16; ++r) p1[r] = __builtin_amdgcn_exp2f(fmaf(p1[r], C, mnC));
}
__device__ __forceinline__ void finishSM(f32x16& p0, f32x16& p1, float alpha, float& l_reg, bf16x8& pa0, bf16x8& pa1, bf16x8& pa2, bf16x8& pa3) {
  float ps = 0;
#pragma unroll
  for (int r = 0; r < 16; ++r) ps += p0[r];
#pragma unroll
  for (int r = 0; r < 16; ++r) ps += p1[r];
  { auto rr = __builtin_amdgcn_permlane32_swap(__float_as_uint(ps), __float_as_uint(ps), false, false);
    ps = __uint_as_float(rr[0]) + __uint_as_float(rr[1]); }
  l_reg = l_reg * alpha + ps;
#define PK4(P, BASE, OUT) do { unsigned a0 = cvtpk(P[BASE + 0], P[BASE + 1]), a1 = cvtpk(P[BASE + 2], P[BASE + 3]);   \
    unsigned b0 = cvtpk(P[BASE + 4], P[BASE + 5]), b1 = cvtpk(P[BASE + 6], P[BASE + 7]);                              \
    auto r0 = __builtin_amdgcn_permlane32_swap(a0, b0, false, false); auto r1 = __builtin_amdgcn_permlane32_swap(a1, b1, false, false); \
    u32x4 w = {r0[0], r1[0], r0[1], r1[1]}; OUT = *reinterpret_cast<bf16x8*>(&w); } while (0)
  PK4(p0, 0, pa0); PK4(p0, 8, pa1); PK4(p1, 0, pa2); PK4(p1, 8, pa3);
#undef PK4
}
__device__ __forceinline__ void qkt(f32x16& p0, f32x16& p1, const LAS char* Ks, const bf16x8* qr, int r32, int hi) {
  p0 = f32x16{}; p1 = f32x16{};
#pragma unroll
  for (int d0 = 0; d0 < 8; ++d0) { const int cb = (d0 * 16 + hi * 8) * 2;
    const bf16x8 b0 = *reinterpret_cast<const LAS bf16x8*>(Ks + KSWZ(r32, cb));
    const bf16x8 b1 = *reinterpret_cast<const LAS bf16x8*>(Ks + KSWZ(32 + r32, cb));
    p0 = __builtin_amdgcn_mfma_f32_32x32x16_bf16(b0, qr[d0], p0, 0, 0, 0);
    p1 = __builtin_amdgcn_mfma_f32_32x32x16_bf16(b1, qr[d0], p1, 0, 0, 0); }
}
__device__ __forceinline__ int v_st(int k, int c) { const int kk = (k & ~0xC) | ((k & 4) << 1) | ((k & 8) >> 1); return ((kk >> 3) * 4 + (c >> 5)) * 512 + ((kk & 7) * 32 + (c & 31)) * 2; }
__device__ __forceinline__ int v_rd_base(int lane) { return ((lane & 3) << 3) | (((lane >> 2) & 3) << 6) | (((lane >> 4) & 1) << 5) | (((lane >> 5) & 1) << 8); }
constexpr int v_rd_off(int d0, int ks, int half) { return d0 * 512 + ks * 4096 + half * 2048; }
template <int OFF> __device__ __forceinline__ s16x4 tr_read(int vb) { s16x4 r; asm volatile("ds_read_b64_tr_b16 %0, %1 offset:%2" : "=&v"(r) : "v"(vb), "i"(OFF) : "memory"); return r; }
template <int D0> __device__ __forceinline__ void pv_one(f32x16& od, int vb, bf16x8 pa0, bf16x8 pa1, bf16x8 pa2, bf16x8 pa3) {
  const s16x4 l0 = tr_read<v_rd_off(D0, 0, 0)>(vb), h0 = tr_read<v_rd_off(D0, 0, 1)>(vb), l1 = tr_read<v_rd_off(D0, 1, 0)>(vb), h1 = tr_read<v_rd_off(D0, 1, 1)>(vb);
  const s16x4 l2 = tr_read<v_rd_off(D0, 2, 0)>(vb), h2 = tr_read<v_rd_off(D0, 2, 1)>(vb), l3 = tr_read<v_rd_off(D0, 3, 0)>(vb), h3 = tr_read<v_rd_off(D0, 3, 1)>(vb);
  asm volatile("s_waitcnt lgkmcnt(0)" ::: "memory"); SBAR();
#define PKV(L, H) (bf16x8){L[0], L[1], L[2], L[3], H[0], H[1], H[2], H[3]}
  od = __builtin_amdgcn_mfma_f32_32x32x16_bf16(pa0, PKV(l0, h0), od, 0, 0, 0);
  od = __builtin_amdgcn_mfma_f32_32x32x16_bf16(pa1, PKV(l1, h1), od, 0, 0, 0);
  od = __builtin_amdgcn_mfma_f32_32x32x16_bf16(pa2, PKV(l2, h2), od, 0, 0, 0);
  od = __builtin_amdgcn_mfma_f32_32x32x16_bf16(pa3, PKV(l3, h3), od, 0, 0, 0);
#undef PKV
}
__device__ __forceinline__ void mask_tile(f32x16& p0, f32x16& p1, int dq) {
  const float NEG = -__builtin_inff();
#pragma unroll
  for (int r = 0; r < 16; ++r) { const int c = (r & 3) + 8 * (r >> 2);
    if ((unsigned)(dq - c) >= 257u) p0[r] = NEG;
    if ((unsigned)(dq - c - 32) >= 257u) p1[r] = NEG; }
}
__device__ __forceinline__ void partialSM2(f32x16& p0, f32x16& p1, float& m_reg, float& mn, float& alpha) {
  float pmax = p0[0];
#pragma unroll
  for (int r = 1; r < 16; ++r) pmax = fmaxf(pmax, p0[r]);
#pragma unroll
  for (int r = 0; r < 16; ++r) pmax = fmaxf(pmax, p1[r]);
  { auto rr = __builtin_amdgcn_permlane32_swap(__float_as_uint(pmax), __float_as_uint(pmax), false, false);
    pmax = fmaxf(__uint_as_float(rr[0]), __uint_as_float(rr[1])); }
  constexpr float C2 = 1.4426950408889634f * SCALE;
  if (__builtin_expect(__all(pmax <= m_reg), 1)) { mn = m_reg; alpha = 1.f; }
  else { mn = fmaxf(m_reg, pmax); alpha = __builtin_amdgcn_exp2f((m_reg - mn) * C2); m_reg = mn; }
  const float mnL = -mn * C2;
#pragma unroll
  for (int r = 0; r < 16; ++r) p0[r] = fmaf(p0[r], C2, mnL);
#pragma unroll
  for (int r = 0; r < 16; ++r) p1[r] = fmaf(p1[r], C2, mnL);
#pragma unroll
  for (int r = 0; r < 16; ++r) p0[r] = __builtin_amdgcn_exp2f(p0[r]);
}
__device__ __forceinline__ void finishSM2(f32x16& p0, f32x16& p1, float alpha, float& l_reg, bf16x8& pa0, bf16x8& pa1, bf16x8& pa2, bf16x8& pa3) {
#pragma unroll
  for (int r = 0; r < 16; ++r) p1[r] = __builtin_amdgcn_exp2f(p1[r]);
  float ps = 0;
#pragma unroll
  for (int r = 0; r < 16; ++r) ps += p0[r];
#pragma unroll
  for (int r = 0; r < 16; ++r) ps += p1[r];
  { auto rr = __builtin_amdgcn_permlane32_swap(__float_as_uint(ps), __float_as_uint(ps), false, false);
    ps = __uint_as_float(rr[0]) + __uint_as_float(rr[1]); }
  l_reg = l_reg * alpha + ps;
#define PK4(P, B_, OUT) do { unsigned a0 = cvtpk(P[B_+0], P[B_+1]), a1 = cvtpk(P[B_+2], P[B_+3]);                          \
      unsigned b0 = cvtpk(P[B_+4], P[B_+5]), b1 = cvtpk(P[B_+6], P[B_+7]);                                             \
      auto r0 = __builtin_amdgcn_permlane32_swap(a0, b0, false, false); auto r1 = __builtin_amdgcn_permlane32_swap(a1, b1, false, false); \
      u32x4 w = {r0[0], r1[0], r0[1], r1[1]}; OUT = *reinterpret_cast<bf16x8*>(&w); } while (0)
  PK4(p0, 0, pa0); PK4(p0, 8, pa1); PK4(p1, 0, pa2); PK4(p1, 8, pa3);
#undef PK4
}
template <int KB, bool SK>
__device__ __forceinline__ void qkt2(f32x16& p0, f32x16& p1, const LAS char* K_lds, int r32, int hi, const bf16x8* qr, bool act) {
  if (SK && !act) { const float NEG = -__builtin_inff();
#pragma unroll
    for (int r = 0; r < 16; ++r) { p0[r] = NEG; p1[r] = NEG; } return; }
  p0 = f32x16{}; p1 = f32x16{};
  const LAS char* kb[4];
#pragma unroll
  for (int dd = 0; dd < 4; ++dd) kb[dd] = K_lds + KB * SHM_K + KSWZ(r32, (dd * 16 + hi * 8) * 2);
#pragma unroll
  for (int d0 = 0; d0 < 8; ++d0) { const LAS char* a = kb[d0 & 3] + (d0 >> 2) * 128;
    const bf16x8 b0 = *reinterpret_cast<const LAS bf16x8*>(a);
    const bf16x8 b1 = *reinterpret_cast<const LAS bf16x8*>(a + 32 * 256);
    p0 = __builtin_amdgcn_mfma_f32_32x32x16_bf16(b0, qr[d0], p0, 0, 0, 0);
    p1 = __builtin_amdgcn_mfma_f32_32x32x16_bf16(b1, qr[d0], p1, 0, 0, 0); }
}
template <int VB, bool SK>
__device__ __forceinline__ void pv_tile2(f32x16* o, int vb0, bf16x8 pa0, bf16x8 pa1, bf16x8 pa2, bf16x8 pa3, bool act) {
  if (SK && !act) return;
#define TRRD(dst, off) asm volatile("ds_read_b64_tr_b16 %0, %1 offset:%2" : "=&v"(dst) : "v"(vb0), "i"(off) : "memory")
#define PV_D0(d0) do { s16x4 l0, l1, l2, l3, h0, h1, h2, h3; constexpr int b_ = VB * SHM_V + v_rd_off(d0, 0, 0); \
      TRRD(l0, b_); TRRD(h0, b_ + 2048); TRRD(l1, b_ + 4096); TRRD(h1, b_ + 6144); TRRD(l2, b_ + 8192); TRRD(h2, b_ + 10240); TRRD(l3, b_ + 12288); TRRD(h3, b_ + 14336); \
      asm volatile("s_waitcnt lgkmcnt(0)" ::: "memory"); SBAR(); \
      o[d0] = __builtin_amdgcn_mfma_f32_32x32x16_bf16(pa0, (bf16x8){l0[0], l0[1], l0[2], l0[3], h0[0], h0[1], h0[2], h0[3]}, o[d0], 0, 0, 0);   \
      o[d0] = __builtin_amdgcn_mfma_f32_32x32x16_bf16(pa1, (bf16x8){l1[0], l1[1], l1[2], l1[3], h1[0], h1[1], h1[2], h1[3]}, o[d0], 0, 0, 0);   \
      o[d0] = __builtin_amdgcn_mfma_f32_32x32x16_bf16(pa2, (bf16x8){l2[0], l2[1], l2[2], l2[3], h2[0], h2[1], h2[2], h2[3]}, o[d0], 0, 0, 0);   \
      o[d0] = __builtin_amdgcn_mfma_f32_32x32x16_bf16(pa3, (bf16x8){l3[0], l3[1], l3[2], l3[3], h3[0], h3[1], h3[2], h3[3]}, o[d0], 0, 0, 0); } while (0)
  PV_D0(0); PV_D0(1); PV_D0(2); PV_D0(3);
#undef PV_D0
#undef TRRD
}
struct Seam { bf16x8 qr[8]; bf16x8 st_v0, st_v1, st_k0, st_k1; };
constexpr int OFF2_V = 0, OFF2_K = 2 * SHM_V, OFF2_WS = 2 * SHM_V + 2 * SHM_K, OFF2_OST = OFF2_WS + 8 * 256;
template <bool WIN, int LDQ, int LDK, int LDO, class Gen>
__device__ __forceinline__ void attn_units(LAS char* lds, int wid, int lane, const Gen& G, int u0, int ustride, int ucount) {
  if (u0 >= ucount) return;
  constexpr bool SK = WIN;
  const int tid = wid * 64 + lane, r32 = lane & 31, hi = lane >> 5;
  LAS char* V_lds = lds + OFF2_V; LAS char* K_lds = lds + OFF2_K;
  LAS float* wsf = (LAS float*)(lds + OFF2_WS) + wid * 64; LAS float* li_l = wsf; LAS float* al_l = wsf + 32;
  LAS char* ost = lds + OFF2_OST + wid * 4096;
  const int sr = tid >> 4, sc = (tid & 15) * 8, vst0 = v_st(sr, sc), vst1 = v_st(32 + sr, sc), kws = KSWZ(sr, sc * 2);
  const int vb0 = (int)(unsigned)(size_t)V_lds + v_rd_base(lane);
  const unsigned kvo0 = (unsigned)((sr * LDK + sc) * 2), kvo1 = (unsigned)(((32 + sr) * LDK + sc) * 2), qo = (unsigned)((((wid * 32 + r32) * LDQ) + hi * 8) * 2);
  Seam S;
#define VMW() asm volatile("s_waitcnt vmcnt(0)" ::: "memory")
#define VMWN(n) asm volatile("s_waitcnt vmcnt(%0)" :: "i"(n) : "memory")
#define SLOAD_H(Kp, Vp, k0) do { const char* kb_ = (const char*)((Kp) + (size_t)(k0) * LDK); const char* vb_ = (const char*)((Vp) + (size_t)(k0) * LDK);     \
                                 S.st_v0 = *(const bf16x8*)(vb_ + kvo0); S.st_v1 = *(const bf16x8*)(vb_ + kvo1); S.st_k0 = *(const bf16x8*)(kb_ + kvo0); S.st_k1 = *(const bf16x8*)(kb_ + kvo1); } while (0)
#define SWRITE_HK(bf) do { *(LAS bf16x8*)(K_lds + (bf) * SHM_K + kws) = S.st_k0; *(LAS bf16x8*)(K_lds + (bf) * SHM_K + kws + 32 * 256) = S.st_k1; } while (0)
#define SWRITE_HV(bf) do { *(LAS bf16x8*)(V_lds + (bf) * SHM_V + vst0) = S.st_v0; *(LAS bf16x8*)(V_lds + (bf) * SHM_V + vst1) = S.st_v1; } while (0)
#define SWRITE_H(bf) do { SWRITE_HV(bf); SWRITE_HK(bf); } while (0)
#define LOADQ(P) do { const char* qb_ = (const char*)G.qb(P); _Pragma("unroll") for (int d0 = 0; d0 < 8; ++d0) S.qr[d0] = *(const bf16x8*)(qb_ + qo + d0 * 32); } while (0)
#define UMAP(uu) ((ucount % 8 == 0 && ustride % 8 == 0) ? (((uu) % ustride) & 7) * (ucount / 8) + ((uu) / ustride) * (ustride / 8) + (((uu) % ustride) >> 3) : (uu))
  int c = __builtin_amdgcn_readfirstlane(UMAP(u0));
  { LOADQ(c); const int kb0 = G.t_lo(c) * KVB; SLOAD_H(G.kh(c), G.vh(c), kb0); VMW(); SWRITE_HK(0); }
  __syncthreads();
  for (int u = u0; u < ucount; u += ustride) {
    const bool has_next = u + ustride < ucount; const int n = __builtin_amdgcn_readfirstlane(has_next ? UMAP(u + ustride) : c);
    const int j_lo = G.t_lo(c), NT = G.t_hi(c) - j_lo;
    const int kbn = G.t_lo(n) * KVB;
    const int qlo = G.qpos0(c) + wid * 32, qm = qlo + r32 - 4 * hi + 128;
    float m_reg = G.m_init(c), l_reg = G.l_init(); f32x16 o[4] = {};
    const bf16_t* Kh = G.kh(c); const bf16_t* Vh = G.vh(c);
#define RESC(a) do { if (__any((a) < 1.f)) { if (hi == 0) al_l[r32] = (a); asm volatile("s_waitcnt lgkmcnt(0)" ::: "memory");              \
                     _Pragma("unroll") for (int d_ = 0; d_ < 4; ++d_) _Pragma("unroll") for (int r = 0; r < 16; ++r) o[d_][r] *= al_l[crow(r, hi)]; } } while (0)
#define KBASE(t) ((j_lo + (t)) * KVB)
#define ACT(t) (!WIN || (KBASE(t) <= qlo + 31 + 128 && KBASE(t) + KVB - 1 >= qlo - 128))
#define MASKT(P0_, P1_, t) do { if (WIN) { const int kb_ = KBASE(t); if (ACT(t) && !(kb_ >= qlo - 97 && kb_ <= qlo + 65)) mask_tile(P0_, P1_, qm - kb_); } } while (0)
#define SEAM_K0() do { VMWN(8); SWRITE_HK(0); SBAR(); } while (0)
    f32x16 pA0, pA1, pB0, pB1; float mnA, mnB, alA, alB; bf16x8 pa0, pa1, pa2, pa3;
    SWRITE_HV(0); SBAR();
    if (NT > 1) SLOAD_H(Kh, Vh, KBASE(1));
    SBAR(); qkt2<0, SK>(pA0, pA1, K_lds, r32, hi, S.qr, ACT(0));
    MASKT(pA0, pA1, 0); partialSM2(pA0, pA1, m_reg, mnA, alA);
    if (NT > 1) { VMW(); SWRITE_H(1); }
    __syncthreads();
#define HALF_STEP(PX0, PX1, mnX, alX, PY0, PY1, alY, t, KB, VB, SB) do {                                                      \
        SBAR(); qkt2<KB, SK>(PX0, PX1, K_lds, r32, hi, S.qr, ACT(t));                                                         \
        finishSM2(PY0, PY1, alY, l_reg, pa0, pa1, pa2, pa3); SBAR();                                                          \
        if ((t) + 1 < NT) { SLOAD_H(Kh, Vh, KBASE((t) + 1)); SBAR(); }                                                        \
        pv_tile2<VB, SK>(o, vb0, pa0, pa1, pa2, pa3, ACT((t) - 1)); MASKT(PX0, PX1, (t)); partialSM2(PX0, PX1, m_reg, mnX, alX); \
        __syncthreads();                                                                                                      \
        if ((t) + 1 < NT) { VMW(); SWRITE_H(SB); }                                                                            \
        RESC(alX); __syncthreads(); } while (0)
    for (int t = 1; t + 1 < NT; t += 2) {
      HALF_STEP(pB0, pB1, mnB, alB, pA0, pA1, alA, t, 1, 0, 0);
      HALF_STEP(pA0, pA1, mnA, alA, pB0, pB1, alB, t + 1, 0, 1, 1);
    }
    const bool even = (NT & 1) == 0;
    if (even) { SBAR(); qkt2<1, SK>(pB0, pB1, K_lds, r32, hi, S.qr, ACT(NT - 1)); SBAR(); }
    SLOAD_H(G.kh(n), G.vh(n), kbn); SBAR();
    LOADQ(n);
    SBAR();
    finishSM2(pA0, pA1, alA, l_reg, pa0, pa1, pa2, pa3); SBAR();
    pv_tile2<0, SK>(o, vb0, pa0, pa1, pa2, pa3, ACT(even ? NT - 2 : NT - 1));
    if (even) { MASKT(pB0, pB1, NT - 1); partialSM2(pB0, pB1, m_reg, mnB, alB); __syncthreads(); RESC(alB);
      finishSM2(pB0, pB1, alB, l_reg, pa0, pa1, pa2, pa3); SBAR(); pv_tile2<1, SK>(o, vb0, pa0, pa1, pa2, pa3, ACT(NT - 1)); }
    SBAR(); SEAM_K0();
    if (hi == 0) li_l[r32] = l_reg; asm volatile("s_waitcnt lgkmcnt(0)" ::: "memory");
    char* obase = (char*)(G.ob(c) + (size_t)(wid * 32) * LDO); const unsigned loff = (unsigned)(((lane >> 4) * LDO + (lane & 15) * 8) * 2);
#pragma unroll
    for (int hf = 0; hf < 2; ++hf) {
#pragma unroll
      for (int rr = 0; rr < 8; ++rr) { const int r = hf * 8 + rr; const int orow = crow(r, hi); const float rl = __builtin_amdgcn_rcpf(li_l[orow]);
#pragma unroll
        for (int d0 = 0; d0 < 4; ++d0) *(LAS unsigned short*)(ost + (orow & 15) * 256 + (d0 * 32 + r32) * 2) = (unsigned short)f2bf(o[d0][r] * rl); }
      asm volatile("s_waitcnt lgkmcnt(0)" ::: "memory");
#pragma unroll
      for (int i = 0; i < 4; ++i) { const int ch = i * 64 + lane, row = ch >> 4, c16 = ch & 15;
        const u32x4 v = *(const LAS u32x4*)(ost + row * 256 + c16 * 16); *(u32x4*)(obase + (size_t)((hf * 16 + i * 4) * LDO * 2) + loff) = v; }
      asm volatile("s_waitcnt lgkmcnt(0)" ::: "memory");
    }
    __syncthreads();
    c = n;
#undef RESC
#undef KBASE
#undef ACT
#undef MASKT
#undef SEAM_K0
#undef HALF_STEP
  }
#undef VMW
#undef VMWN
#undef SLOAD_H
#undef SWRITE_HK
#undef SWRITE_HV
#undef SWRITE_H
#undef LOADQ
#undef UMAP
}
#undef KSWZ
#undef SBAR
}
struct GenWin {
    const bf16_t* Q; const bf16_t* Kb; const bf16_t* Vb; bf16_t* O; const float* sink;
    __device__ __forceinline__ int qblk(int u) const { return (u / 3) & 15; }
    __device__ __forceinline__ int head(int u) const { return ((u / 48) & 3) * 3 + u % 3; }
    __device__ __forceinline__ size_t row0(int u) const { return (size_t)(u / 192) * SEQ + 256 * qblk(u); }
    __device__ __forceinline__ const bf16_t* qb(int u) const { return Q + row0(u) * MIXW + head(u) * HD; }
    __device__ __forceinline__ const bf16_t* kh(int u) const { return Kb + (size_t)(u / 192) * SEQ * KVW + ((u / 48) & 3) * HD; }
    __device__ __forceinline__ const bf16_t* vh(int u) const { return Vb + (size_t)(u / 192) * SEQ * KVW + ((u / 48) & 3) * HD; }
    __device__ __forceinline__ bf16_t* ob(int u) const { return O + row0(u) * DM + head(u) * HD; }
    __device__ __forceinline__ int t_lo(int u) const { const int q = qblk(u); return 4 * q - 2 < 0 ? 0 : 4 * q - 2; }
    __device__ __forceinline__ int t_hi(int u) const { const int q = qblk(u); return 4 * q + 6 > 64 ? 64 : 4 * q + 6; }
    __device__ __forceinline__ int qpos0(int u) const { return 256 * qblk(u); }
    __device__ __forceinline__ float m_init(int u) const { return sink[head(u)] * (1.0f / att::SCALE); }
    __device__ __forceinline__ float l_init() const { return 1.0f; }
};
__device__ __forceinline__ void phase_attn_mfma(const Frame& F, CAP a, int jl) {
    unsigned char* ws = a->ws;
    const GenWin G{(const bf16_t*)(ws + WS_R1 + R1_Q), (const bf16_t*)(ws + WS_R1 + R1_K), (const bf16_t*)(ws + WS_R1 + R1_V), (bf16_t*)(ws + WS_R1 + R1_CONCAT), a->in[15] + (size_t)jl * NQH};
    att::attn_units<true, MIXW, KVW, DM>((LAS char*)F.lds, F.wave, F.lane, G, (int)blockIdx.x, F.G, NBATCH * NQH * 16);
}
struct GenMem {
    const bf16_t* QM; const bf16_t* KV; bf16_t* O; int layer;
    __device__ __forceinline__ size_t row0(int u) const { return (size_t)(u >> 6) * SEQ + 256 * (u & 15); }
    __device__ __forceinline__ const bf16_t* qb(int u) const { return QM + row0(u) * MEMW + ((u >> 4) & 3) * HD; }
    __device__ __forceinline__ const bf16_t* kh(int u) const { return KV + (size_t)(u >> 6) * NMEM * 4096 + layer * 1024 + ((u >> 4) & 3) * HD; }
    __device__ __forceinline__ const bf16_t* vh(int u) const { return kh(u) + 512; }
    __device__ __forceinline__ bf16_t* ob(int u) const { return O + row0(u) * DM + MIXW + ((u >> 4) & 3) * HD; }
    __device__ __forceinline__ int t_lo(int) const { return 0; }
    __device__ __forceinline__ int t_hi(int) const { return 4; }
    __device__ __forceinline__ int qpos0(int) const { return 0; }
    __device__ __forceinline__ float m_init(int) const { return -1e30f; }
    __device__ __forceinline__ float l_init() const { return 0.f; }
};
__device__ __forceinline__ void phase_memattn_mfma(const Frame& F, CAP a, int layer, bf16_t* O) {
    unsigned char* ws = a->ws;
    const GenMem G{(const bf16_t*)(ws + WS_R1 + R1_QM), (const bf16_t*)(ws + WS_MEMKV), O, layer};
    att::attn_units<false, MEMW, 4096, DM>((LAS char*)F.lds, F.wave, F.lane, G, (int)blockIdx.x, F.G, NBATCH * 4 * 16);
}

__device__ __forceinline__ CAP get_args() { CAP p = (CAP)__builtin_amdgcn_kernarg_segment_ptr(); asm volatile("" : "+s"(p)); return p; }
__device__ __forceinline__ bool run_ok(int id) { CAP a = get_args(); return a->lin_lo <= id && id < a->lin_hi; }
__device__ __forceinline__ Frame make_frame(unsigned char* lds_raw, int wave_s) {
    Frame F; const int l_ = lane_id_opaque();
    F.lds = (LAS unsigned char*)lds_raw; F.lane = l_; F.wave = wave_s; F.tid = wave_s * 64 + l_;
    F.G = gridDim.x; F.gw = blockIdx.x * NWAVES + F.wave; F.NGW = F.G * NWAVES; return F;
}
__global__ void __launch_bounds__(NWAVES * 64, 2) mk_fwd(Args args_unused) {
    extern __shared__ __attribute__((aligned(16))) unsigned char lds_raw[];
    int wave_s = __builtin_amdgcn_readfirstlane((int)threadIdx.x >> 6); asm volatile("" : "+s"(wave_s));
    { const int t = wave_s * 64 + lane_id_opaque(); for (int u = t; u < (LDS_BYTES - LDSCTL_OFF) / 4; u += NWAVES * 64) ((LAS unsigned*)((LAS unsigned char*)lds_raw + LDSCTL_OFF))[u] = 0u; }
    __syncthreads();
#if !MK_MULTI
    { CAP a = get_args(); if (wave_s == 0 && lane_id_opaque() == 0 && xb_xcc_id() != (blockIdx.x & 7u)) (void)xb_add((unsigned*)(a->ws + WS_CTL) + CW_BAR + GB_FLAG, 1u); }
    { CAP a = get_args(); (void)xcd_barrier_post((unsigned*)(a->ws + WS_CTL) + CW_BAR, (volatile LAS unsigned*)((LAS unsigned char*)lds_raw + MISC_OFF) + 8, wave_s == 0 && lane_id_opaque() == 0); }
#define SEAM() do { CAP a_ = get_args(); XcdBarrier bar_; bar_.bar = (unsigned*)(a_->ws + WS_CTL) + CW_BAR; bar_.x = xb_xcc_id(); bar_.st = (volatile LAS unsigned*)((LAS unsigned char*)lds_raw + MISC_OFF) + 8; xcd_barrier(bar_, wave_s == 0 && lane_id_opaque() == 0); } while (0)
#define GSEAM() do { CAP a_ = get_args(); unsigned* gb_ = (unsigned*)(a_->ws + WS_CTL) + CW_BAR; \
        const bool fast_ = (gridDim.x & 7u) == 0u && (MTOK / NSPLIT / pg8::BM / pg8::WGM) % pg8::NXCD == 0 && __builtin_amdgcn_readfirstlane(xb_ld(&gb_[GB_FLAG])) == 0u; \
        if (fast_) group_barrier(gb_, wave_s == 0 && lane_id_opaque() == 0); else SEAM(); } while (0)
#else
#define SEAM() do {} while (0)
#define GSEAM() do {} while (0)
#endif
#define RUN(id) run_ok(id)
#define PH() CAP a = get_args(); Frame F = make_frame(lds_raw, wave_s); unsigned char* const ws = a->ws; (void)ws; (void)F
#define STATS(which) ((float*)(ws + WS_STATS) + (size_t)(which) * MTOK * 2)
#define PARTP ((float*)(ws + WS_PART))
#define CSBW(l) ((float*)(ws + WS_CSBW) + (size_t)(l) * 32768)

    if (RUN(0)) { PH(); phase_pr0(F, a); } SEAM();
    if (RUN(1)) {
        { PH();
        pg8::GemmPlain g{(const bf16_t*)(ws + WS_R1 + R1_MEMB), (const bf16_t*)(ws + WS_R1 + R1_WMKV), DM, DM};
        pg8::StaticOrder S; S.init(NMEMROWS, 4096, F.G, (int)blockIdx.x);
        pg8::EpiPlainBf16 E{(bf16_t*)(ws + WS_MEMKV), 4096};
        pg8::gemm_phase(F.lds, F.wave, g, S, E); }
        { PH(); phase_kt(F, a); }
    } SEAM();

    { constexpr int layer = 0; constexpr int base = 2 + 32 * layer; constexpr bool attn = layer & 1; constexpr int j = layer >> 1; (void)j;

                if constexpr (layer == 0) { if (RUN(base + 0)) { PH(); phase_wconv(F, a, layer); } SEAM(); }
        if constexpr (!attn) {
                    if (RUN(base + 1)) { PH();
                cvt_fold(F, CSBW(layer) + 16384);
                pg8::GemmPlain g{(const bf16_t*)(ws + WS_XB), (const bf16_t*)(ws + WS_WIN), DM, DM}; pg8::StaticOrder S; S.init(MTOK, 2048, F.G, (int)blockIdx.x);
                pg8::EpiInSsm<(layer > 0)> E{(bf16_t*)(ws + WS_R1 + R1_UH), (bf16_t*)(ws + WS_R1 + R1_QM), pg8::Fold{STATS(1), CSBW(layer), CSBW(layer) + 8192}};
                pg8::gemm_phase(F.lds, F.wave, g, S, E);
            } SEAM();
        if (RUN(base + 2)) {
            { PH();
                pg8::GemmSsm g{(const bf16_t*)(ws + WS_R1 + R1_UH), (const bf16_t*)(ws + WS_SWG), 256, 512}; pg8::SsmOrder S{F.G, (int)blockIdx.x};
                pg8::EpiG1 E{(bf16_t*)(ws + WS_R1 + R1_G)};
                pg8::gemm_phase(F.lds, F.wave, g, S, E); }
            __builtin_amdgcn_fence(__ATOMIC_ACQUIRE, "agent");
            { PH(); phase_scan(F, a, j); }
            asm volatile("s_waitcnt vmcnt(0)" ::: "memory"); __syncthreads(); __builtin_amdgcn_fence(__ATOMIC_ACQUIRE, "agent");
            { PH();
                pg8::GemmSsm g{(const bf16_t*)(ws + WS_R1 + R1_UH), (const bf16_t*)(ws + WS_SWY), 512, 512}; pg8::SsmOrder S{F.G, (int)blockIdx.x};
                pg8::EpiG2 E{(bf16_t*)(ws + WS_R1 + R1_Z)};
                pg8::gemm_phase(F.lds, F.wave, g, S, E); }
        } SEAM();
            constexpr size_t ZOFF = WS_R1 + R1_Z, CCOFF = WS_R1 + R1_CONCAT;
                    if (RUN(base + 5)) {
                { PH();
                pg8::GemmPlain g{(const bf16_t*)(ws + ZOFF), (const bf16_t*)(ws + WS_WGLU), MIXW, MIXW}; pg8::StaticOrder S; S.init(MTOK, 3072, F.G, (int)blockIdx.x);
                pg8::EpiGlu E{(bf16_t*)(ws + CCOFF)};
                pg8::gemm_phase(F.lds, F.wave, g, S, E); }
                { PH(); phase_memattn_mfma(F, a, layer, (bf16_t*)(ws + CCOFF)); }
            } SEAM();
                    if (RUN(base + 6)) { PH();
                pg8::GemmPlain g{(const bf16_t*)(ws + CCOFF), (const bf16_t*)(ws + WS_WOUT), DM, DM}; pg8::StaticOrder S; S.init(MTOK, DM, F.G, (int)blockIdx.x);
                if constexpr (layer == 0) { pg8::EpiResidB<0> E{a->in[0], a->in[1], MROWS_PROMPT, nullptr, nullptr, nullptr, (bf16_t*)(ws + WS_XB), PARTP, 0, F.lds};
                    pg8::gemm_phase(F.lds, F.wave, g, S, E); }
                else { constexpr int lp = layer > 0 ? layer - 1 : 0; pg8::EpiResidB<1> E{nullptr, nullptr, 0, STATS(1), a->in[22] + (size_t)lp * DM, a->in[23] + (size_t)lp * DM, (bf16_t*)(ws + WS_XB), PARTP, 0, F.lds};
                    pg8::gemm_phase(F.lds, F.wave, g, S, E); }
            } SEAM();
        } else {
                    if (RUN(base + 1)) { PH();
                cvt_fold(F, CSBW(layer) + 16384);
                pg8::GemmPlain g{(const bf16_t*)(ws + WS_XB), (const bf16_t*)(ws + WS_WIN), DM, DM}; pg8::StaticOrder S; S.init(MTOK, 3072, F.G, (int)blockIdx.x);
                pg8::EpiInAttn<true> E{ws + WS_R1, (const float*)(ws + WS_ROPE), pg8::Fold{STATS(1), CSBW(layer), CSBW(layer) + 8192}};
                pg8::gemm_phase(F.lds, F.wave, g, S, E);
            } SEAM();
                    if (RUN(base + 2)) { { PH(); phase_attn_mfma(F, a, j); } { PH(); phase_memattn_mfma(F, a, layer, (bf16_t*)(ws + WS_R1 + R1_CONCAT)); } } SEAM();
                    if (RUN(base + 6)) { PH();
                pg8::GemmPlain g{(const bf16_t*)(ws + WS_R1 + R1_CONCAT), (const bf16_t*)(ws + WS_WOUT), DM, DM}; pg8::StaticOrder S; S.init(MTOK, DM, F.G, (int)blockIdx.x);
                constexpr int lp = layer > 0 ? layer - 1 : 0; pg8::EpiResidB<1> E{nullptr, nullptr, 0, STATS(1), a->in[22] + (size_t)lp * DM, a->in[23] + (size_t)lp * DM, (bf16_t*)(ws + WS_XB), PARTP, 0, F.lds};
                pg8::gemm_phase(F.lds, F.wave, g, S, E);
            } SEAM();
        }

        { constexpr int half = 0; constexpr int roff = half * (MTOK / NSPLIT);

                        if (RUN(base + 8 + 2 * half)) { PH();
                pg8::GemmPlain g{(const bf16_t*)(ws + WS_XB) + (size_t)roff * DM, (const bf16_t*)(ws + WS_WFF1), DM, DM}; pg8::StaticOrder S; S.init(MTOK / NSPLIT, DFF, F.G, (int)blockIdx.x);
                local_row_stats(F, S, PARTP, STATS(0), roff);
                pg8::EpiSqRelu E{(bf16_t*)(ws + WS_R1 + R1_H), DFF, pg8::Fold{STATS(0) + 2 * (size_t)roff, CSBW(layer) + 16384, CSBW(layer) + 24576}};
                pg8::gemm_phase(F.lds, F.wave, g, S, E);
            } GSEAM();
                        if (RUN(base + 9 + 2 * half)) { PH();
                pg8::GemmPlain g{(const bf16_t*)(ws + WS_R1 + R1_H), (const bf16_t*)(ws + WS_WFF2), DFF, DFF}; pg8::StaticOrder S; S.init(MTOK / NSPLIT, DM, F.G, (int)blockIdx.x);
                pg8::EpiResidB<1> E{nullptr, nullptr, 0, STATS(0), a->in[18] + (size_t)layer * DM, a->in[19] + (size_t)layer * DM, (bf16_t*)(ws + WS_XB), PARTP, roff, F.lds};
                pg8::gemm_phase(F.lds, F.wave, g, S, E);
            } if constexpr (half + 1 < NSPLIT) GSEAM(); else SEAM();
                }
        { constexpr int half = 1; constexpr int roff = half * (MTOK / NSPLIT);

                        if (RUN(base + 8 + 2 * half)) { PH();
                pg8::GemmPlain g{(const bf16_t*)(ws + WS_XB) + (size_t)roff * DM, (const bf16_t*)(ws + WS_WFF1), DM, DM}; pg8::StaticOrder S; S.init(MTOK / NSPLIT, DFF, F.G, (int)blockIdx.x);
                local_row_stats(F, S, PARTP, STATS(0), roff);
                pg8::EpiSqRelu E{(bf16_t*)(ws + WS_R1 + R1_H), DFF, pg8::Fold{STATS(0) + 2 * (size_t)roff, CSBW(layer) + 16384, CSBW(layer) + 24576}};
                pg8::gemm_phase(F.lds, F.wave, g, S, E);
            } GSEAM();
                        if (RUN(base + 9 + 2 * half)) { PH();
                pg8::GemmPlain g{(const bf16_t*)(ws + WS_R1 + R1_H), (const bf16_t*)(ws + WS_WFF2), DFF, DFF}; pg8::StaticOrder S; S.init(MTOK / NSPLIT, DM, F.G, (int)blockIdx.x);
                pg8::EpiResidB<1> E{nullptr, nullptr, 0, STATS(0), a->in[18] + (size_t)layer * DM, a->in[19] + (size_t)layer * DM, (bf16_t*)(ws + WS_XB), PARTP, roff, F.lds};
                pg8::gemm_phase(F.lds, F.wave, g, S, E);
            } if constexpr (half + 1 < NSPLIT) GSEAM(); else SEAM();
                }
            if constexpr (layer < 3) { if (RUN(base + 24)) { { PH(); phase_finalize(F, PARTP, STATS(1)); } { PH(); phase_wconv(F, a, layer + 1); } } SEAM(); }
                if constexpr (layer == 3) { if (RUN(base + 25)) { PH(); phase_ln_final(F, (const bf16_t*)(ws + WS_XB), a->out, a->in[22] + (size_t)layer * DM, a->in[23] + (size_t)layer * DM); } }
        }
    { constexpr int layer = 1; constexpr int base = 2 + 32 * layer; constexpr bool attn = layer & 1; constexpr int j = layer >> 1; (void)j;

                if constexpr (layer == 0) { if (RUN(base + 0)) { PH(); phase_wconv(F, a, layer); } SEAM(); }
        if constexpr (!attn) {
                    if (RUN(base + 1)) { PH();
                cvt_fold(F, CSBW(layer) + 16384);
                pg8::GemmPlain g{(const bf16_t*)(ws + WS_XB), (const bf16_t*)(ws + WS_WIN), DM, DM}; pg8::StaticOrder S; S.init(MTOK, 2048, F.G, (int)blockIdx.x);
                pg8::EpiInSsm<(layer > 0)> E{(bf16_t*)(ws + WS_R1 + R1_UH), (bf16_t*)(ws + WS_R1 + R1_QM), pg8::Fold{STATS(1), CSBW(layer), CSBW(layer) + 8192}};
                pg8::gemm_phase(F.lds, F.wave, g, S, E);
            } SEAM();
        if (RUN(base + 2)) {
            { PH();
                pg8::GemmSsm g{(const bf16_t*)(ws + WS_R1 + R1_UH), (const bf16_t*)(ws + WS_SWG), 256, 512}; pg8::SsmOrder S{F.G, (int)blockIdx.x};
                pg8::EpiG1 E{(bf16_t*)(ws + WS_R1 + R1_G)};
                pg8::gemm_phase(F.lds, F.wave, g, S, E); }
            __builtin_amdgcn_fence(__ATOMIC_ACQUIRE, "agent");
            { PH(); phase_scan(F, a, j); }
            asm volatile("s_waitcnt vmcnt(0)" ::: "memory"); __syncthreads(); __builtin_amdgcn_fence(__ATOMIC_ACQUIRE, "agent");
            { PH();
                pg8::GemmSsm g{(const bf16_t*)(ws + WS_R1 + R1_UH), (const bf16_t*)(ws + WS_SWY), 512, 512}; pg8::SsmOrder S{F.G, (int)blockIdx.x};
                pg8::EpiG2 E{(bf16_t*)(ws + WS_R1 + R1_Z)};
                pg8::gemm_phase(F.lds, F.wave, g, S, E); }
        } SEAM();
            constexpr size_t ZOFF = WS_R1 + R1_Z, CCOFF = WS_R1 + R1_CONCAT;
                    if (RUN(base + 5)) {
                { PH();
                pg8::GemmPlain g{(const bf16_t*)(ws + ZOFF), (const bf16_t*)(ws + WS_WGLU), MIXW, MIXW}; pg8::StaticOrder S; S.init(MTOK, 3072, F.G, (int)blockIdx.x);
                pg8::EpiGlu E{(bf16_t*)(ws + CCOFF)};
                pg8::gemm_phase(F.lds, F.wave, g, S, E); }
                { PH(); phase_memattn_mfma(F, a, layer, (bf16_t*)(ws + CCOFF)); }
            } SEAM();
                    if (RUN(base + 6)) { PH();
                pg8::GemmPlain g{(const bf16_t*)(ws + CCOFF), (const bf16_t*)(ws + WS_WOUT), DM, DM}; pg8::StaticOrder S; S.init(MTOK, DM, F.G, (int)blockIdx.x);
                if constexpr (layer == 0) { pg8::EpiResidB<0> E{a->in[0], a->in[1], MROWS_PROMPT, nullptr, nullptr, nullptr, (bf16_t*)(ws + WS_XB), PARTP, 0, F.lds};
                    pg8::gemm_phase(F.lds, F.wave, g, S, E); }
                else { constexpr int lp = layer > 0 ? layer - 1 : 0; pg8::EpiResidB<1> E{nullptr, nullptr, 0, STATS(1), a->in[22] + (size_t)lp * DM, a->in[23] + (size_t)lp * DM, (bf16_t*)(ws + WS_XB), PARTP, 0, F.lds};
                    pg8::gemm_phase(F.lds, F.wave, g, S, E); }
            } SEAM();
        } else {
                    if (RUN(base + 1)) { PH();
                cvt_fold(F, CSBW(layer) + 16384);
                pg8::GemmPlain g{(const bf16_t*)(ws + WS_XB), (const bf16_t*)(ws + WS_WIN), DM, DM}; pg8::StaticOrder S; S.init(MTOK, 3072, F.G, (int)blockIdx.x);
                pg8::EpiInAttn<true> E{ws + WS_R1, (const float*)(ws + WS_ROPE), pg8::Fold{STATS(1), CSBW(layer), CSBW(layer) + 8192}};
                pg8::gemm_phase(F.lds, F.wave, g, S, E);
            } SEAM();
                    if (RUN(base + 2)) { { PH(); phase_attn_mfma(F, a, j); } { PH(); phase_memattn_mfma(F, a, layer, (bf16_t*)(ws + WS_R1 + R1_CONCAT)); } } SEAM();
                    if (RUN(base + 6)) { PH();
                pg8::GemmPlain g{(const bf16_t*)(ws + WS_R1 + R1_CONCAT), (const bf16_t*)(ws + WS_WOUT), DM, DM}; pg8::StaticOrder S; S.init(MTOK, DM, F.G, (int)blockIdx.x);
                constexpr int lp = layer > 0 ? layer - 1 : 0; pg8::EpiResidB<1> E{nullptr, nullptr, 0, STATS(1), a->in[22] + (size_t)lp * DM, a->in[23] + (size_t)lp * DM, (bf16_t*)(ws + WS_XB), PARTP, 0, F.lds};
                pg8::gemm_phase(F.lds, F.wave, g, S, E);
            } SEAM();
        }

        { constexpr int half = 0; constexpr int roff = half * (MTOK / NSPLIT);

                        if (RUN(base + 8 + 2 * half)) { PH();
                pg8::GemmPlain g{(const bf16_t*)(ws + WS_XB) + (size_t)roff * DM, (const bf16_t*)(ws + WS_WFF1), DM, DM}; pg8::StaticOrder S; S.init(MTOK / NSPLIT, DFF, F.G, (int)blockIdx.x);
                local_row_stats(F, S, PARTP, STATS(0), roff);
                pg8::EpiSqRelu E{(bf16_t*)(ws + WS_R1 + R1_H), DFF, pg8::Fold{STATS(0) + 2 * (size_t)roff, CSBW(layer) + 16384, CSBW(layer) + 24576}};
                pg8::gemm_phase(F.lds, F.wave, g, S, E);
            } GSEAM();
                        if (RUN(base + 9 + 2 * half)) { PH();
                pg8::GemmPlain g{(const bf16_t*)(ws + WS_R1 + R1_H), (const bf16_t*)(ws + WS_WFF2), DFF, DFF}; pg8::StaticOrder S; S.init(MTOK / NSPLIT, DM, F.G, (int)blockIdx.x);
                pg8::EpiResidB<1> E{nullptr, nullptr, 0, STATS(0), a->in[18] + (size_t)layer * DM, a->in[19] + (size_t)layer * DM, (bf16_t*)(ws + WS_XB), PARTP, roff, F.lds};
                pg8::gemm_phase(F.lds, F.wave, g, S, E);
            } if constexpr (half + 1 < NSPLIT) GSEAM(); else SEAM();
                }
        { constexpr int half = 1; constexpr int roff = half * (MTOK / NSPLIT);

                        if (RUN(base + 8 + 2 * half)) { PH();
                pg8::GemmPlain g{(const bf16_t*)(ws + WS_XB) + (size_t)roff * DM, (const bf16_t*)(ws + WS_WFF1), DM, DM}; pg8::StaticOrder S; S.init(MTOK / NSPLIT, DFF, F.G, (int)blockIdx.x);
                local_row_stats(F, S, PARTP, STATS(0), roff);
                pg8::EpiSqRelu E{(bf16_t*)(ws + WS_R1 + R1_H), DFF, pg8::Fold{STATS(0) + 2 * (size_t)roff, CSBW(layer) + 16384, CSBW(layer) + 24576}};
                pg8::gemm_phase(F.lds, F.wave, g, S, E);
            } GSEAM();
                        if (RUN(base + 9 + 2 * half)) { PH();
                pg8::GemmPlain g{(const bf16_t*)(ws + WS_R1 + R1_H), (const bf16_t*)(ws + WS_WFF2), DFF, DFF}; pg8::StaticOrder S; S.init(MTOK / NSPLIT, DM, F.G, (int)blockIdx.x);
                pg8::EpiResidB<1> E{nullptr, nullptr, 0, STATS(0), a->in[18] + (size_t)layer * DM, a->in[19] + (size_t)layer * DM, (bf16_t*)(ws + WS_XB), PARTP, roff, F.lds};
                pg8::gemm_phase(F.lds, F.wave, g, S, E);
            } if constexpr (half + 1 < NSPLIT) GSEAM(); else SEAM();
                }
            if constexpr (layer < 3) { if (RUN(base + 24)) { { PH(); phase_finalize(F, PARTP, STATS(1)); } { PH(); phase_wconv(F, a, layer + 1); } } SEAM(); }
                if constexpr (layer == 3) { if (RUN(base + 25)) { PH(); phase_ln_final(F, (const bf16_t*)(ws + WS_XB), a->out, a->in[22] + (size_t)layer * DM, a->in[23] + (size_t)layer * DM); } }
        }
    { constexpr int layer = 2; constexpr int base = 2 + 32 * layer; constexpr bool attn = layer & 1; constexpr int j = layer >> 1; (void)j;

                if constexpr (layer == 0) { if (RUN(base + 0)) { PH(); phase_wconv(F, a, layer); } SEAM(); }
        if constexpr (!attn) {
                    if (RUN(base + 1)) { PH();
                cvt_fold(F, CSBW(layer) + 16384);
                pg8::GemmPlain g{(const bf16_t*)(ws + WS_XB), (const bf16_t*)(ws + WS_WIN), DM, DM}; pg8::StaticOrder S; S.init(MTOK, 2048, F.G, (int)blockIdx.x);
                pg8::EpiInSsm<(layer > 0)> E{(bf16_t*)(ws + WS_R1 + R1_UH), (bf16_t*)(ws + WS_R1 + R1_QM), pg8::Fold{STATS(1), CSBW(layer), CSBW(layer) + 8192}};
                pg8::gemm_phase(F.lds, F.wave, g, S, E);
            } SEAM();
        if (RUN(base + 2)) {
            { PH();
                pg8::GemmSsm g{(const bf16_t*)(ws + WS_R1 + R1_UH), (const bf16_t*)(ws + WS_SWG), 256, 512}; pg8::SsmOrder S{F.G, (int)blockIdx.x};
                pg8::EpiG1 E{(bf16_t*)(ws + WS_R1 + R1_G)};
                pg8::gemm_phase(F.lds, F.wave, g, S, E); }
            __builtin_amdgcn_fence(__ATOMIC_ACQUIRE, "agent");
            { PH(); phase_scan(F, a, j); }
            asm volatile("s_waitcnt vmcnt(0)" ::: "memory"); __syncthreads(); __builtin_amdgcn_fence(__ATOMIC_ACQUIRE, "agent");
            { PH();
                pg8::GemmSsm g{(const bf16_t*)(ws + WS_R1 + R1_UH), (const bf16_t*)(ws + WS_SWY), 512, 512}; pg8::SsmOrder S{F.G, (int)blockIdx.x};
                pg8::EpiG2 E{(bf16_t*)(ws + WS_R1 + R1_Z)};
                pg8::gemm_phase(F.lds, F.wave, g, S, E); }
        } SEAM();
            constexpr size_t ZOFF = WS_R1 + R1_Z, CCOFF = WS_R1 + R1_CONCAT;
                    if (RUN(base + 5)) {
                { PH();
                pg8::GemmPlain g{(const bf16_t*)(ws + ZOFF), (const bf16_t*)(ws + WS_WGLU), MIXW, MIXW}; pg8::StaticOrder S; S.init(MTOK, 3072, F.G, (int)blockIdx.x);
                pg8::EpiGlu E{(bf16_t*)(ws + CCOFF)};
                pg8::gemm_phase(F.lds, F.wave, g, S, E); }
                { PH(); phase_memattn_mfma(F, a, layer, (bf16_t*)(ws + CCOFF)); }
            } SEAM();
                    if (RUN(base + 6)) { PH();
                pg8::GemmPlain g{(const bf16_t*)(ws + CCOFF), (const bf16_t*)(ws + WS_WOUT), DM, DM}; pg8::StaticOrder S; S.init(MTOK, DM, F.G, (int)blockIdx.x);
                if constexpr (layer == 0) { pg8::EpiResidB<0> E{a->in[0], a->in[1], MROWS_PROMPT, nullptr, nullptr, nullptr, (bf16_t*)(ws + WS_XB), PARTP, 0, F.lds};
                    pg8::gemm_phase(F.lds, F.wave, g, S, E); }
                else { constexpr int lp = layer > 0 ? layer - 1 : 0; pg8::EpiResidB<1> E{nullptr, nullptr, 0, STATS(1), a->in[22] + (size_t)lp * DM, a->in[23] + (size_t)lp * DM, (bf16_t*)(ws + WS_XB), PARTP, 0, F.lds};
                    pg8::gemm_phase(F.lds, F.wave, g, S, E); }
            } SEAM();
        } else {
                    if (RUN(base + 1)) { PH();
                cvt_fold(F, CSBW(layer) + 16384);
                pg8::GemmPlain g{(const bf16_t*)(ws + WS_XB), (const bf16_t*)(ws + WS_WIN), DM, DM}; pg8::StaticOrder S; S.init(MTOK, 3072, F.G, (int)blockIdx.x);
                pg8::EpiInAttn<true> E{ws + WS_R1, (const float*)(ws + WS_ROPE), pg8::Fold{STATS(1), CSBW(layer), CSBW(layer) + 8192}};
                pg8::gemm_phase(F.lds, F.wave, g, S, E);
            } SEAM();
                    if (RUN(base + 2)) { { PH(); phase_attn_mfma(F, a, j); } { PH(); phase_memattn_mfma(F, a, layer, (bf16_t*)(ws + WS_R1 + R1_CONCAT)); } } SEAM();
                    if (RUN(base + 6)) { PH();
                pg8::GemmPlain g{(const bf16_t*)(ws + WS_R1 + R1_CONCAT), (const bf16_t*)(ws + WS_WOUT), DM, DM}; pg8::StaticOrder S; S.init(MTOK, DM, F.G, (int)blockIdx.x);
                constexpr int lp = layer > 0 ? layer - 1 : 0; pg8::EpiResidB<1> E{nullptr, nullptr, 0, STATS(1), a->in[22] + (size_t)lp * DM, a->in[23] + (size_t)lp * DM, (bf16_t*)(ws + WS_XB), PARTP, 0, F.lds};
                pg8::gemm_phase(F.lds, F.wave, g, S, E);
            } SEAM();
        }

        { constexpr int half = 0; constexpr int roff = half * (MTOK / NSPLIT);

                        if (RUN(base + 8 + 2 * half)) { PH();
                pg8::GemmPlain g{(const bf16_t*)(ws + WS_XB) + (size_t)roff * DM, (const bf16_t*)(ws + WS_WFF1), DM, DM}; pg8::StaticOrder S; S.init(MTOK / NSPLIT, DFF, F.G, (int)blockIdx.x);
                local_row_stats(F, S, PARTP, STATS(0), roff);
                pg8::EpiSqRelu E{(bf16_t*)(ws + WS_R1 + R1_H), DFF, pg8::Fold{STATS(0) + 2 * (size_t)roff, CSBW(layer) + 16384, CSBW(layer) + 24576}};
                pg8::gemm_phase(F.lds, F.wave, g, S, E);
            } GSEAM();
                        if (RUN(base + 9 + 2 * half)) { PH();
                pg8::GemmPlain g{(const bf16_t*)(ws + WS_R1 + R1_H), (const bf16_t*)(ws + WS_WFF2), DFF, DFF}; pg8::StaticOrder S; S.init(MTOK / NSPLIT, DM, F.G, (int)blockIdx.x);
                pg8::EpiResidB<1> E{nullptr, nullptr, 0, STATS(0), a->in[18] + (size_t)layer * DM, a->in[19] + (size_t)layer * DM, (bf16_t*)(ws + WS_XB), PARTP, roff, F.lds};
                pg8::gemm_phase(F.lds, F.wave, g, S, E);
            } if constexpr (half + 1 < NSPLIT) GSEAM(); else SEAM();
                }
        { constexpr int half = 1; constexpr int roff = half * (MTOK / NSPLIT);

                        if (RUN(base + 8 + 2 * half)) { PH();
                pg8::GemmPlain g{(const bf16_t*)(ws + WS_XB) + (size_t)roff * DM, (const bf16_t*)(ws + WS_WFF1), DM, DM}; pg8::StaticOrder S; S.init(MTOK / NSPLIT, DFF, F.G, (int)blockIdx.x);
                local_row_stats(F, S, PARTP, STATS(0), roff);
                pg8::EpiSqRelu E{(bf16_t*)(ws + WS_R1 + R1_H), DFF, pg8::Fold{STATS(0) + 2 * (size_t)roff, CSBW(layer) + 16384, CSBW(layer) + 24576}};
                pg8::gemm_phase(F.lds, F.wave, g, S, E);
            } GSEAM();
                        if (RUN(base + 9 + 2 * half)) { PH();
                pg8::GemmPlain g{(const bf16_t*)(ws + WS_R1 + R1_H), (const bf16_t*)(ws + WS_WFF2), DFF, DFF}; pg8::StaticOrder S; S.init(MTOK / NSPLIT, DM, F.G, (int)blockIdx.x);
                pg8::EpiResidB<1> E{nullptr, nullptr, 0, STATS(0), a->in[18] + (size_t)layer * DM, a->in[19] + (size_t)layer * DM, (bf16_t*)(ws + WS_XB), PARTP, roff, F.lds};
                pg8::gemm_phase(F.lds, F.wave, g, S, E);
            } if constexpr (half + 1 < NSPLIT) GSEAM(); else SEAM();
                }
            if constexpr (layer < 3) { if (RUN(base + 24)) { { PH(); phase_finalize(F, PARTP, STATS(1)); } { PH(); phase_wconv(F, a, layer + 1); } } SEAM(); }
                if constexpr (layer == 3) { if (RUN(base + 25)) { PH(); phase_ln_final(F, (const bf16_t*)(ws + WS_XB), a->out, a->in[22] + (size_t)layer * DM, a->in[23] + (size_t)layer * DM); } }
        }
    { constexpr int layer = 3; constexpr int base = 2 + 32 * layer; constexpr bool attn = layer & 1; constexpr int j = layer >> 1; (void)j;

                if constexpr (layer == 0) { if (RUN(base + 0)) { PH(); phase_wconv(F, a, layer); } SEAM(); }
        if constexpr (!attn) {
                    if (RUN(base + 1)) { PH();
                cvt_fold(F, CSBW(layer) + 16384);
                pg8::GemmPlain g{(const bf16_t*)(ws + WS_XB), (const bf16_t*)(ws + WS_WIN), DM, DM}; pg8::StaticOrder S; S.init(MTOK, 2048, F.G, (int)blockIdx.x);
                pg8::EpiInSsm<(layer > 0)> E{(bf16_t*)(ws + WS_R1 + R1_UH), (bf16_t*)(ws + WS_R1 + R1_QM), pg8::Fold{STATS(1), CSBW(layer), CSBW(layer) + 8192}};
                pg8::gemm_phase(F.lds, F.wave, g, S, E);
            } SEAM();
        if (RUN(base + 2)) {
            { PH();
                pg8::GemmSsm g{(const bf16_t*)(ws + WS_R1 + R1_UH), (const bf16_t*)(ws + WS_SWG), 256, 512}; pg8::SsmOrder S{F.G, (int)blockIdx.x};
                pg8::EpiG1 E{(bf16_t*)(ws + WS_R1 + R1_G)};
                pg8::gemm_phase(F.lds, F.wave, g, S, E); }
            __builtin_amdgcn_fence(__ATOMIC_ACQUIRE, "agent");
            { PH(); phase_scan(F, a, j); }
            asm volatile("s_waitcnt vmcnt(0)" ::: "memory"); __syncthreads(); __builtin_amdgcn_fence(__ATOMIC_ACQUIRE, "agent");
            { PH();
                pg8::GemmSsm g{(const bf16_t*)(ws + WS_R1 + R1_UH), (const bf16_t*)(ws + WS_SWY), 512, 512}; pg8::SsmOrder S{F.G, (int)blockIdx.x};
                pg8::EpiG2 E{(bf16_t*)(ws + WS_R1 + R1_Z)};
                pg8::gemm_phase(F.lds, F.wave, g, S, E); }
        } SEAM();
            constexpr size_t ZOFF = WS_R1 + R1_Z, CCOFF = WS_R1 + R1_CONCAT;
                    if (RUN(base + 5)) {
                { PH();
                pg8::GemmPlain g{(const bf16_t*)(ws + ZOFF), (const bf16_t*)(ws + WS_WGLU), MIXW, MIXW}; pg8::StaticOrder S; S.init(MTOK, 3072, F.G, (int)blockIdx.x);
                pg8::EpiGlu E{(bf16_t*)(ws + CCOFF)};
                pg8::gemm_phase(F.lds, F.wave, g, S, E); }
                { PH(); phase_memattn_mfma(F, a, layer, (bf16_t*)(ws + CCOFF)); }
            } SEAM();
                    if (RUN(base + 6)) { PH();
                pg8::GemmPlain g{(const bf16_t*)(ws + CCOFF), (const bf16_t*)(ws + WS_WOUT), DM, DM}; pg8::StaticOrder S; S.init(MTOK, DM, F.G, (int)blockIdx.x);
                if constexpr (layer == 0) { pg8::EpiResidB<0> E{a->in[0], a->in[1], MROWS_PROMPT, nullptr, nullptr, nullptr, (bf16_t*)(ws + WS_XB), PARTP, 0, F.lds};
                    pg8::gemm_phase(F.lds, F.wave, g, S, E); }
                else { constexpr int lp = layer > 0 ? layer - 1 : 0; pg8::EpiResidB<1> E{nullptr, nullptr, 0, STATS(1), a->in[22] + (size_t)lp * DM, a->in[23] + (size_t)lp * DM, (bf16_t*)(ws + WS_XB), PARTP, 0, F.lds};
                    pg8::gemm_phase(F.lds, F.wave, g, S, E); }
            } SEAM();
        } else {
                    if (RUN(base + 1)) { PH();
                cvt_fold(F, CSBW(layer) + 16384);
                pg8::GemmPlain g{(const bf16_t*)(ws + WS_XB), (const bf16_t*)(ws + WS_WIN), DM, DM}; pg8::StaticOrder S; S.init(MTOK, 3072, F.G, (int)blockIdx.x);
                pg8::EpiInAttn<true> E{ws + WS_R1, (const float*)(ws + WS_ROPE), pg8::Fold{STATS(1), CSBW(layer), CSBW(layer) + 8192}};
                pg8::gemm_phase(F.lds, F.wave, g, S, E);
            } SEAM();
                    if (RUN(base + 2)) { { PH(); phase_attn_mfma(F, a, j); } { PH(); phase_memattn_mfma(F, a, layer, (bf16_t*)(ws + WS_R1 + R1_CONCAT)); } } SEAM();
                    if (RUN(base + 6)) { PH();
                pg8::GemmPlain g{(const bf16_t*)(ws + WS_R1 + R1_CONCAT), (const bf16_t*)(ws + WS_WOUT), DM, DM}; pg8::StaticOrder S; S.init(MTOK, DM, F.G, (int)blockIdx.x);
                constexpr int lp = layer > 0 ? layer - 1 : 0; pg8::EpiResidB<1> E{nullptr, nullptr, 0, STATS(1), a->in[22] + (size_t)lp * DM, a->in[23] + (size_t)lp * DM, (bf16_t*)(ws + WS_XB), PARTP, 0, F.lds};
                pg8::gemm_phase(F.lds, F.wave, g, S, E);
            } SEAM();
        }

        { constexpr int half = 0; constexpr int roff = half * (MTOK / NSPLIT);

                        if (RUN(base + 8 + 2 * half)) { PH();
                pg8::GemmPlain g{(const bf16_t*)(ws + WS_XB) + (size_t)roff * DM, (const bf16_t*)(ws + WS_WFF1), DM, DM}; pg8::StaticOrder S; S.init(MTOK / NSPLIT, DFF, F.G, (int)blockIdx.x);
                local_row_stats(F, S, PARTP, STATS(0), roff);
                pg8::EpiSqRelu E{(bf16_t*)(ws + WS_R1 + R1_H), DFF, pg8::Fold{STATS(0) + 2 * (size_t)roff, CSBW(layer) + 16384, CSBW(layer) + 24576}};
                pg8::gemm_phase(F.lds, F.wave, g, S, E);
            } GSEAM();
                        if (RUN(base + 9 + 2 * half)) { PH();
                pg8::GemmPlain g{(const bf16_t*)(ws + WS_R1 + R1_H), (const bf16_t*)(ws + WS_WFF2), DFF, DFF}; pg8::StaticOrder S; S.init(MTOK / NSPLIT, DM, F.G, (int)blockIdx.x);
                pg8::EpiResidB<1> E{nullptr, nullptr, 0, STATS(0), a->in[18] + (size_t)layer * DM, a->in[19] + (size_t)layer * DM, (bf16_t*)(ws + WS_XB), PARTP, roff, F.lds};
                pg8::gemm_phase(F.lds, F.wave, g, S, E);
            } if constexpr (half + 1 < NSPLIT) GSEAM(); else SEAM();
                }
        { constexpr int half = 1; constexpr int roff = half * (MTOK / NSPLIT);

                        if (RUN(base + 8 + 2 * half)) { PH();
                pg8::GemmPlain g{(const bf16_t*)(ws + WS_XB) + (size_t)roff * DM, (const bf16_t*)(ws + WS_WFF1), DM, DM}; pg8::StaticOrder S; S.init(MTOK / NSPLIT, DFF, F.G, (int)blockIdx.x);
                local_row_stats(F, S, PARTP, STATS(0), roff);
                pg8::EpiSqRelu E{(bf16_t*)(ws + WS_R1 + R1_H), DFF, pg8::Fold{STATS(0) + 2 * (size_t)roff, CSBW(layer) + 16384, CSBW(layer) + 24576}};
                pg8::gemm_phase(F.lds, F.wave, g, S, E);
            } GSEAM();
                        if (RUN(base + 9 + 2 * half)) { PH();
                pg8::GemmPlain g{(const bf16_t*)(ws + WS_R1 + R1_H), (const bf16_t*)(ws + WS_WFF2), DFF, DFF}; pg8::StaticOrder S; S.init(MTOK / NSPLIT, DM, F.G, (int)blockIdx.x);
                pg8::EpiResidB<1> E{nullptr, nullptr, 0, STATS(0), a->in[18] + (size_t)layer * DM, a->in[19] + (size_t)layer * DM, (bf16_t*)(ws + WS_XB), PARTP, roff, F.lds};
                pg8::gemm_phase(F.lds, F.wave, g, S, E);
            } if constexpr (half + 1 < NSPLIT) GSEAM(); else SEAM();
                }
            if constexpr (layer < 3) { if (RUN(base + 24)) { { PH(); phase_finalize(F, PARTP, STATS(1)); } { PH(); phase_wconv(F, a, layer + 1); } } SEAM(); }
                if constexpr (layer == 3) { if (RUN(base + 25)) { PH(); phase_ln_final(F, (const bf16_t*)(ws + WS_XB), a->out, a->in[22] + (size_t)layer * DM, a->in[23] + (size_t)layer * DM); } }
        }
#undef RUN
#undef SEAM
#undef PH
}

extern "C" void kernel_launch(void* const* d_in, const int* in_sizes, int n_in, void* d_out, int out_size, void* d_ws, size_t ws_size, hipStream_t stream) {
    static int grid = 0;
    if (grid == 0) {
        if (n_in != 24 || out_size != MTOK * DM || ws_size < WS_END) { fprintf(stderr, "kernel_launch: unexpected shapes: n_in %d out %d ws %zu (need %zu)\n", n_in, out_size, ws_size, (size_t)WS_END); grid = -1; return; }
        int dev = 0, cus = 0;
        if (hipGetDevice(&dev) != hipSuccess || hipDeviceGetAttribute(&cus, hipDeviceAttributeMultiprocessorCount, dev) != hipSuccess) { grid = -1; return; }
        if (hipFuncSetAttribute((const void*)mk_fwd, hipFuncAttributeMaxDynamicSharedMemorySize, LDS_BYTES) != hipSuccess) { fprintf(stderr, "kernel_launch: hipFuncSetAttribute failed\n"); grid = -1; return; }
        int per_cu = 0;
        if (hipOccupancyMaxActiveBlocksPerMultiprocessor(&per_cu, (const void*)mk_fwd, NWAVES * 64, LDS_BYTES) != hipSuccess || per_cu < 1) fprintf(stderr, "kernel_launch: occupancy query says %d\n", per_cu);
        (void)hipGetLastError();
        grid = cus;
    }
    if (grid < 0) return;
    (void)hipMemsetAsync((char*)d_ws + WS_CTL, 0, CTL_ZERO_BYTES, stream);
    Args a{};
    for (int i = 0; i < 24; ++i) a.in[i] = (const float*)d_in[i];
    a.out = (float*)d_out; a.ws = (unsigned char*)d_ws;
#if MK_MULTI
    for (int id = 0; id < 2 + 32 * 4; ++id) { a.lin_lo = id; a.lin_hi = id + 1; hipLaunchKernelGGL(mk_fwd, dim3(grid), dim3(NWAVES * 64), LDS_BYTES, stream, a); }
#else
    a.lin_lo = 0; a.lin_hi = 1 << 20;
    hipLaunchKernelGGL(mk_fwd, dim3(grid), dim3(NWAVES * 64), LDS_BYTES, stream, a);
#endif
    const hipError_t le = hipPeekAtLastError();
    if (le != hipSuccess) fprintf(stderr, "kernel_launch: launch failed: %s\n", hipGetErrorName(le));
}
```

Before: 16.52 ms.

## Compute LN row stats in an XCD-local finalize phase after the output projection

Moves the per-row LayerNorm statistic reduction out of each FFN1 GEMM prologue into a dedicated finalize phase placed after the output-projection GEMM. The output-projection tile order is remapped so that each XCD produces the rows it will later consume. This lets the finalize and the following FFN phase use a group-local barrier (GSEAM) instead of a full grid barrier. The FFN hidden buffer is also relocated in the workspace, likely to avoid aliasing with the concat buffer now that phases overlap more loosely. The risk is that the new mapping, together with the weaker barriers, is only valid when the grid size is a multiple of 8, which the code guards with CLS_OK.

```diff
diff --git a/kernel.hip b/kernel.hip
--- a/kernel.hip
+++ b/kernel.hip
@@ -56,7 +56,7 @@
 #ifndef NSPLIT
 #define NSPLIT 2
 #endif
-constexpr size_t R1_H = 0;
+constexpr size_t R1_H = 240 * MiB;
 constexpr size_t R1_MEMB = 0;
 constexpr size_t R1_WMKV = 16 * MiB;
 constexpr int CW_BAR = 4096;
@@ -92,12 +92,14 @@
     __device__ __forceinline__ const char* b_tile(const Unit& u) const { return (const char*)(Bt + (size_t)u.pn * 256 * K); }
 };
 struct StaticOrder {
-    int nM, nN, nwg, G, c;
+    int nM, nN, nwg, G, c, ffn = 0;
     __device__ void init(int M, int N, int G_, int c_) { nM = M / BM; nN = N / BM; nwg = nM * nN; G = G_; c = c_; }
     __device__ bool next(int i, Unit& u) const {
         const long L = (long)i * G + c; if (L >= nwg) return false;
         int wgid = (int)L; { const int q = nwg / NXCD, r = nwg % NXCD, xcd = wgid % NXCD, off = wgid / NXCD; wgid = (xcd < r ? xcd * (q + 1) : r * (q + 1) + (xcd - r) * q) + off; }
-        const int nig = WGM * nN, gid = wgid / nig, fm = gid * WGM, gsz = (nM - fm) < WGM ? (nM - fm) : WGM;
+        const int nig = WGM * nN; int gid = wgid / nig;
+        if (ffn) { constexpr int GP = MTOK / NSPLIT / BM / WGM / NXCD; const int x = gid / (GP * NSPLIT), k = gid % (GP * NSPLIT); gid = (k / GP) * (GP * NXCD) + x * GP + k % GP; }
+        const int fm = gid * WGM, gsz = (nM - fm) < WGM ? (nM - fm) : WGM;
         u.pm = fm + ((wgid % nig) % gsz); u.pn = (wgid % nig) / gsz; return true;
     }
     __device__ __forceinline__ void a_ready(const Unit&) const {}
@@ -740,13 +742,13 @@
         const float S = ((a0[0] + a0[2]) + (a1[0] + a1[2])) + ((a2[0] + a2[2]) + (a3[0] + a3[2])), Q = ((a0[1] + a0[3]) + (a1[1] + a1[3])) + ((a2[1] + a2[3]) + (a3[1] + a3[3]));
         const float mu = S * (1.0f / DM); *(f32x2*)(st + 2 * (size_t)r) = (f32x2){mu, 1.0f / sqrtf(Q * (1.0f / DM) - mu * mu + LN_EPS)}; }
 }
-template <class Sched> __device__ __forceinline__ void local_row_stats(const Frame& F, const Sched& S, const float* part, float* st, int row_off) {
-    pg8::Unit u; int last = -1;
-    for (int i = 0; S.next(i, u); ++i) { if (u.pm == last) continue; last = u.pm;
-        if (F.tid < 256) { const int r = row_off + u.pm * 256 + F.tid; const f32x4* p = (const f32x4*)(part + (size_t)r * 16); const f32x4 a0 = p[0], a1 = p[1], a2 = p[2], a3 = p[3];
-            const float Sm = ((a0[0] + a0[2]) + (a1[0] + a1[2])) + ((a2[0] + a2[2]) + (a3[0] + a3[2])), Q = ((a0[1] + a0[3]) + (a1[1] + a1[3])) + ((a2[1] + a2[3]) + (a3[1] + a3[3]));
-            const float mu = Sm * (1.0f / DM); *(f32x2*)(st + 2 * (size_t)r) = (f32x2){mu, 1.0f / sqrtf(Q * (1.0f / DM) - mu * mu + LN_EPS)}; } }
-    asm volatile("s_waitcnt vmcnt(0)" ::: "memory"); __syncthreads(); __builtin_amdgcn_fence(__ATOMIC_ACQUIRE, "agent");
+__device__ __forceinline__ void phase_finalize_cls(const Frame& F, const float* part, float* st) {
+    constexpr int RPC = MTOK / 8, TPH = MTOK / NSPLIT / 256 / 8;
+    const int x = blockIdx.x & 7, rank = blockIdx.x >> 3, nrank = F.G >> 3;
+    for (int t = rank * 512 + F.tid; t < RPC; t += nrank * 512) { const int pmi = t >> 8, r = ((pmi / TPH) * (MTOK / NSPLIT / 256) + x * TPH + pmi % TPH) * 256 + (t & 255);
+        const f32x4* p = (const f32x4*)(part + (size_t)r * 16); const f32x4 a0 = p[0], a1 = p[1], a2 = p[2], a3 = p[3];
+        const float S = ((a0[0] + a0[2]) + (a1[0] + a1[2])) + ((a2[0] + a2[2]) + (a3[0] + a3[2])), Q = ((a0[1] + a0[3]) + (a1[1] + a1[3])) + ((a2[1] + a2[3]) + (a3[1] + a3[3]));
+        const float mu = S * (1.0f / DM); *(f32x2*)(st + 2 * (size_t)r) = (f32x2){mu, 1.0f / sqrtf(Q * (1.0f / DM) - mu * mu + LN_EPS)}; }
 }
 __device__ __forceinline__ void cvt_fold(const Frame& F, float* fx) { for (int i = blockIdx.x * 512 + F.tid; i < 16384; i += F.G * 512) fx[i] = (float)((const int*)fx)[i] * 5.9604644775390625e-08f; }
 __device__ __forceinline__ void phase_ln_final(const Frame& F, const bf16_t* vb, float* out, const float* gam, const float* bet) {
@@ -1086,6 +1088,7 @@
 #define SEAM() do {} while (0)
 #define GSEAM() do {} while (0)
 #endif
+#define CLS_OK ((gridDim.x & 7u) == 0u && (MTOK / NSPLIT / pg8::BM / pg8::WGM) % pg8::NXCD == 0 && (MTOK / pg8::BM / pg8::WGM) % (pg8::NXCD * NSPLIT) == 0)
 #define RUN(id) run_ok(id)
 #define PH() CAP a = get_args(); Frame F = make_frame(lds_raw, wave_s); unsigned char* const ws = a->ws; (void)ws; (void)F
 #define STATS(which) ((float*)(ws + WS_STATS) + (size_t)(which) * MTOK * 2)
@@ -1134,12 +1137,13 @@
                 { PH(); phase_memattn_mfma(F, a, layer, (bf16_t*)(ws + CCOFF)); }
             } SEAM();
                     if (RUN(base + 6)) { PH();
-                pg8::GemmPlain g{(const bf16_t*)(ws + CCOFF), (const bf16_t*)(ws + WS_WOUT), DM, DM}; pg8::StaticOrder S; S.init(MTOK, DM, F.G, (int)blockIdx.x);
+                pg8::GemmPlain g{(const bf16_t*)(ws + CCOFF), (const bf16_t*)(ws + WS_WOUT), DM, DM}; pg8::StaticOrder S; S.init(MTOK, DM, F.G, (int)blockIdx.x); S.ffn = CLS_OK;
                 if constexpr (layer == 0) { pg8::EpiResidB<0> E{a->in[0], a->in[1], MROWS_PROMPT, nullptr, nullptr, nullptr, (bf16_t*)(ws + WS_XB), PARTP, 0, F.lds};
                     pg8::gemm_phase(F.lds, F.wave, g, S, E); }
                 else { constexpr int lp = layer > 0 ? layer - 1 : 0; pg8::EpiResidB<1> E{nullptr, nullptr, 0, STATS(1), a->in[22] + (size_t)lp * DM, a->in[23] + (size_t)lp * DM, (bf16_t*)(ws + WS_XB), PARTP, 0, F.lds};
                     pg8::gemm_phase(F.lds, F.wave, g, S, E); }
-            } SEAM();
+            } if (CLS_OK) GSEAM(); else SEAM();
+            if (RUN(base + 7)) { PH(); if (CLS_OK) phase_finalize_cls(F, PARTP, STATS(0)); else phase_finalize(F, PARTP, STATS(0)); } if (CLS_OK) GSEAM(); else SEAM();
         } else {
                     if (RUN(base + 1)) { PH();
                 cvt_fold(F, CSBW(layer) + 16384);
@@ -1149,17 +1153,17 @@
             } SEAM();
                     if (RUN(base + 2)) { { PH(); phase_attn_mfma(F, a, j); } { PH(); phase_memattn_mfma(F, a, layer, (bf16_t*)(ws + WS_R1 + R1_CONCAT)); } } SEAM();
                     if (RUN(base + 6)) { PH();
-                pg8::GemmPlain g{(const bf16_t*)(ws + WS_R1 + R1_CONCAT), (const bf16_t*)(ws + WS_WOUT), DM, DM}; pg8::StaticOrder S; S.init(MTOK, DM, F.G, (int)blockIdx.x);
+                pg8::GemmPlain g{(const bf16_t*)(ws + WS_R1 + R1_CONCAT), (const bf16_t*)(ws + WS_WOUT), DM, DM}; pg8::StaticOrder S; S.init(MTOK, DM, F.G, (int)blockIdx.x); S.ffn = CLS_OK;
                 constexpr int lp = layer > 0 ? layer - 1 : 0; pg8::EpiResidB<1> E{nullptr, nullptr, 0, STATS(1), a->in[22] + (size_t)lp * DM, a->in[23] + (size_t)lp * DM, (bf16_t*)(ws + WS_XB), PARTP, 0, F.lds};
                 pg8::gemm_phase(F.lds, F.wave, g, S, E);
-            } SEAM();
+            } if (CLS_OK) GSEAM(); else SEAM();
+            if (RUN(base + 7)) { PH(); if (CLS_OK) phase_finalize_cls(F, PARTP, STATS(0)); else phase_finalize(F, PARTP, STATS(0)); } if (CLS_OK) GSEAM(); else SEAM();
         }
 
         { constexpr int half = 0; constexpr int roff = half * (MTOK / NSPLIT);
 
                         if (RUN(base + 8 + 2 * half)) { PH();
                 pg8::GemmPlain g{(const bf16_t*)(ws + WS_XB) + (size_t)roff * DM, (const bf16_t*)(ws + WS_WFF1), DM, DM}; pg8::StaticOrder S; S.init(MTOK / NSPLIT, DFF, F.G, (int)blockIdx.x);
-                local_row_stats(F, S, PARTP, STATS(0), roff);
                 pg8::EpiSqRelu E{(bf16_t*)(ws + WS_R1 + R1_H), DFF, pg8::Fold{STATS(0) + 2 * (size_t)roff, CSBW(layer) + 16384, CSBW(layer) + 24576}};
                 pg8::gemm_phase(F.lds, F.wave, g, S, E);
             } GSEAM();
@@ -1173,7 +1177,6 @@
 
                         if (RUN(base + 8 + 2 * half)) { PH();
                 pg8::GemmPlain g{(const bf16_t*)(ws + WS_XB) + (size_t)roff * DM, (const bf16_t*)(ws + WS_WFF1), DM, DM}; pg8::StaticOrder S; S.init(MTOK / NSPLIT, DFF, F.G, (int)blockIdx.x);
-                local_row_stats(F, S, PARTP, STATS(0), roff);
                 pg8::EpiSqRelu E{(bf16_t*)(ws + WS_R1 + R1_H), DFF, pg8::Fold{STATS(0) + 2 * (size_t)roff, CSBW(layer) + 16384, CSBW(layer) + 24576}};
                 pg8::gemm_phase(F.lds, F.wave, g, S, E);
             } GSEAM();
@@ -1218,12 +1221,13 @@
                 { PH(); phase_memattn_mfma(F, a, layer, (bf16_t*)(ws + CCOFF)); }
             } SEAM();
                     if (RUN(base + 6)) { PH();
-                pg8::GemmPlain g{(const bf16_t*)(ws + CCOFF), (const bf16_t*)(ws + WS_WOUT), DM, DM}; pg8::StaticOrder S; S.init(MTOK, DM, F.G, (int)blockIdx.x);
+                pg8::GemmPlain g{(const bf16_t*)(ws + CCOFF), (const bf16_t*)(ws + WS_WOUT), DM, DM}; pg8::StaticOrder S; S.init(MTOK, DM, F.G, (int)blockIdx.x); S.ffn = CLS_OK;
                 if constexpr (layer == 0) { pg8::EpiResidB<0> E{a->in[0], a->in[1], MROWS_PROMPT, nullptr, nullptr, nullptr, (bf16_t*)(ws + WS_XB), PARTP, 0, F.lds};
                     pg8::gemm_phase(F.lds, F.wave, g, S, E); }
                 else { constexpr int lp = layer > 0 ? layer - 1 : 0; pg8::EpiResidB<1> E{nullptr, nullptr, 0, STATS(1), a->in[22] + (size_t)lp * DM, a->in[23] + (size_t)lp * DM, (bf16_t*)(ws + WS_XB), PARTP, 0, F.lds};
                     pg8::gemm_phase(F.lds, F.wave, g, S, E); }
-            } SEAM();
+            } if (CLS_OK) GSEAM(); else SEAM();
+            if (RUN(base + 7)) { PH(); if (CLS_OK) phase_finalize_cls(F, PARTP, STATS(0)); else phase_finalize(F, PARTP, STATS(0)); } if (CLS_OK) GSEAM(); else SEAM();
         } else {
                     if (RUN(base + 1)) { PH();
                 cvt_fold(F, CSBW(layer) + 16384);
@@ -1233,17 +1237,17 @@
             } SEAM();
                     if (RUN(base + 2)) { { PH(); phase_attn_mfma(F, a, j); } { PH(); phase_memattn_mfma(F, a, layer, (bf16_t*)(ws + WS_R1 + R1_CONCAT)); } } SEAM();
                     if (RUN(base + 6)) { PH();
-                pg8::GemmPlain g{(const bf16_t*)(ws + WS_R1 + R1_CONCAT), (const bf16_t*)(ws + WS_WOUT), DM, DM}; pg8::StaticOrder S; S.init(MTOK, DM, F.G, (int)blockIdx.x);
+                pg8::GemmPlain g{(const bf16_t*)(ws + WS_R1 + R1_CONCAT), (const bf16_t*)(ws + WS_WOUT), DM, DM}; pg8::StaticOrder S; S.init(MTOK, DM, F.G, (int)blockIdx.x); S.ffn = CLS_OK;
                 constexpr int lp = layer > 0 ? layer - 1 : 0; pg8::EpiResidB<1> E{nullptr, nullptr, 0, STATS(1), a->in[22] + (size_t)lp * DM, a->in[23] + (size_t)lp * DM, (bf16_t*)(ws + WS_XB), PARTP, 0, F.lds};
                 pg8::gemm_phase(F.lds, F.wave, g, S, E);
-            } SEAM();
+            } if (CLS_OK) GSEAM(); else SEAM();
+            if (RUN(base + 7)) { PH(); if (CLS_OK) phase_finalize_cls(F, PARTP, STATS(0)); else phase_finalize(F, PARTP, STATS(0)); } if (CLS_OK) GSEAM(); else SEAM();
         }
 
         { constexpr int half = 0; constexpr int roff = half * (MTOK / NSPLIT);
 
                         if (RUN(base + 8 + 2 * half)) { PH();
                 pg8::GemmPlain g{(const bf16_t*)(ws + WS_XB) + (size_t)roff * DM, (const bf16_t*)(ws + WS_WFF1), DM, DM}; pg8::StaticOrder S; S.init(MTOK / NSPLIT, DFF, F.G, (int)blockIdx.x);
-                local_row_stats(F, S, PARTP, STATS(0), roff);
                 pg8::EpiSqRelu E{(bf16_t*)(ws + WS_R1 + R1_H), DFF, pg8::Fold{STATS(0) + 2 * (size_t)roff, CSBW(layer) + 16384, CSBW(layer) + 24576}};
                 pg8::gemm_phase(F.lds, F.wave, g, S, E);
             } GSEAM();
@@ -1257,7 +1261,6 @@
 
                         if (RUN(base + 8 + 2 * half)) { PH();
                 pg8::GemmPlain g{(const bf16_t*)(ws + WS_XB) + (size_t)roff * DM, (const bf16_t*)(ws + WS_WFF1), DM, DM}; pg8::StaticOrder S; S.init(MTOK / NSPLIT, DFF, F.G, (int)blockIdx.x);
-                local_row_stats(F, S, PARTP, STATS(0), roff);
                 pg8::EpiSqRelu E{(bf16_t*)(ws + WS_R1 + R1_H), DFF, pg8::Fold{STATS(0) + 2 * (size_t)roff, CSBW(layer) + 16384, CSBW(layer) + 24576}};
                 pg8::gemm_phase(F.lds, F.wave, g, S, E);
             } GSEAM();
@@ -1302,12 +1305,13 @@
                 { PH(); phase_memattn_mfma(F, a, layer, (bf16_t*)(ws + CCOFF)); }
             } SEAM();
                     if (RUN(base + 6)) { PH();
-                pg8::GemmPlain g{(const bf16_t*)(ws + CCOFF), (const bf16_t*)(ws + WS_WOUT), DM, DM}; pg8::StaticOrder S; S.init(MTOK, DM, F.G, (int)blockIdx.x);
+                pg8::GemmPlain g{(const bf16_t*)(ws + CCOFF), (const bf16_t*)(ws + WS_WOUT), DM, DM}; pg8::StaticOrder S; S.init(MTOK, DM, F.G, (int)blockIdx.x); S.ffn = CLS_OK;
                 if constexpr (layer == 0) { pg8::EpiResidB<0> E{a->in[0], a->in[1], MROWS_PROMPT, nullptr, nullptr, nullptr, (bf16_t*)(ws + WS_XB), PARTP, 0, F.lds};
                     pg8::gemm_phase(F.lds, F.wave, g, S, E); }
                 else { constexpr int lp = layer > 0 ? layer - 1 : 0; pg8::EpiResidB<1> E{nullptr, nullptr, 0, STATS(1), a->in[22] + (size_t)lp * DM, a->in[23] + (size_t)lp * DM, (bf16_t*)(ws + WS_XB), PARTP, 0, F.lds};
                     pg8::gemm_phase(F.lds, F.wave, g, S, E); }
-            } SEAM();
+            } if (CLS_OK) GSEAM(); else SEAM();
+            if (RUN(base + 7)) { PH(); if (CLS_OK) phase_finalize_cls(F, PARTP, STATS(0)); else phase_finalize(F, PARTP, STATS(0)); } if (CLS_OK) GSEAM(); else SEAM();
         } else {
                     if (RUN(base + 1)) { PH();
                 cvt_fold(F, CSBW(layer) + 16384);
@@ -1317,17 +1321,17 @@
             } SEAM();
                     if (RUN(base + 2)) { { PH(); phase_attn_mfma(F, a, j); } { PH(); phase_memattn_mfma(F, a, layer, (bf16_t*)(ws + WS_R1 + R1_CONCAT)); } } SEAM();
                     if (RUN(base + 6)) { PH();
-                pg8::GemmPlain g{(const bf16_t*)(ws + WS_R1 + R1_CONCAT), (const bf16_t*)(ws + WS_WOUT), DM, DM}; pg8::StaticOrder S; S.init(MTOK, DM, F.G, (int)blockIdx.x);
+                pg8::GemmPlain g{(const bf16_t*)(ws + WS_R1 + R1_CONCAT), (const bf16_t*)(ws + WS_WOUT), DM, DM}; pg8::StaticOrder S; S.init(MTOK, DM, F.G, (int)blockIdx.x); S.ffn = CLS_OK;
                 constexpr int lp = layer > 0 ? layer - 1 : 0; pg8::EpiResidB<1> E{nullptr, nullptr, 0, STATS(1), a->in[22] + (size_t)lp * DM, a->in[23] + (size_t)lp * DM, (bf16_t*)(ws + WS_XB), PARTP, 0, F.lds};
                 pg8::gemm_phase(F.lds, F.wave, g, S, E);
-            } SEAM();
+            } if (CLS_OK) GSEAM(); else SEAM();
+            if (RUN(base + 7)) { PH(); if (CLS_OK) phase_finalize_cls(F, PARTP, STATS(0)); else phase_finalize(F, PARTP, STATS(0)); } if (CLS_OK) GSEAM(); else SEAM();
         }
 
         { constexpr int half = 0; constexpr int roff = half * (MTOK / NSPLIT);
 
                         if (RUN(base + 8 + 2 * half)) { PH();
                 pg8::GemmPlain g{(const bf16_t*)(ws + WS_XB) + (size_t)roff * DM, (const bf16_t*)(ws + WS_WFF1), DM, DM}; pg8::StaticOrder S; S.init(MTOK / NSPLIT, DFF, F.G, (int)blockIdx.x);
-                local_row_stats(F, S, PARTP, STATS(0), roff);
                 pg8::EpiSqRelu E{(bf16_t*)(ws + WS_R1 + R1_H), DFF, pg8::Fold{STATS(0) + 2 * (size_t)roff, CSBW(layer) + 16384, CSBW(layer) + 24576}};
                 pg8::gemm_phase(F.lds, F.wave, g, S, E);
             } GSEAM();
@@ -1341,7 +1345,6 @@
 
                         if (RUN(base + 8 + 2 * half)) { PH();
                 pg8::GemmPlain g{(const bf16_t*)(ws + WS_XB) + (size_t)roff * DM, (const bf16_t*)(ws + WS_WFF1), DM, DM}; pg8::StaticOrder S; S.init(MTOK / NSPLIT, DFF, F.G, (int)blockIdx.x);
-                local_row_stats(F, S, PARTP, STATS(0), roff);
                 pg8::EpiSqRelu E{(bf16_t*)(ws + WS_R1 + R1_H), DFF, pg8::Fold{STATS(0) + 2 * (size_t)roff, CSBW(layer) + 16384, CSBW(layer) + 24576}};
                 pg8::gemm_phase(F.lds, F.wave, g, S, E);
             } GSEAM();
@@ -1386,12 +1389,13 @@
                 { PH(); phase_memattn_mfma(F, a, layer, (bf16_t*)(ws + CCOFF)); }
             } SEAM();
                     if (RUN(base + 6)) { PH();
-                pg8::GemmPlain g{(const bf16_t*)(ws + CCOFF), (const bf16_t*)(ws + WS_WOUT), DM, DM}; pg8::StaticOrder S; S.init(MTOK, DM, F.G, (int)blockIdx.x);
+                pg8::GemmPlain g{(const bf16_t*)(ws + CCOFF), (const bf16_t*)(ws + WS_WOUT), DM, DM}; pg8::StaticOrder S; S.init(MTOK, DM, F.G, (int)blockIdx.x); S.ffn = CLS_OK;
                 if constexpr (layer == 0) { pg8::EpiResidB<0> E{a->in[0], a->in[1], MROWS_PROMPT, nullptr, nullptr, nullptr, (bf16_t*)(ws + WS_XB), PARTP, 0, F.lds};
                     pg8::gemm_phase(F.lds, F.wave, g, S, E); }
                 else { constexpr int lp = layer > 0 ? layer - 1 : 0; pg8::EpiResidB<1> E{nullptr, nullptr, 0, STATS(1), a->in[22] + (size_t)lp * DM, a->in[23] + (size_t)lp * DM, (bf16_t*)(ws + WS_XB), PARTP, 0, F.lds};
                     pg8::gemm_phase(F.lds, F.wave, g, S, E); }
-            } SEAM();
+            } if (CLS_OK) GSEAM(); else SEAM();
+            if (RUN(base + 7)) { PH(); if (CLS_OK) phase_finalize_cls(F, PARTP, STATS(0)); else phase_finalize(F, PARTP, STATS(0)); } if (CLS_OK) GSEAM(); else SEAM();
         } else {
                     if (RUN(base + 1)) { PH();
                 cvt_fold(F, CSBW(layer) + 16384);
@@ -1401,17 +1405,17 @@
             } SEAM();
                     if (RUN(base + 2)) { { PH(); phase_attn_mfma(F, a, j); } { PH(); phase_memattn_mfma(F, a, layer, (bf16_t*)(ws + WS_R1 + R1_CONCAT)); } } SEAM();
                     if (RUN(base + 6)) { PH();
-                pg8::GemmPlain g{(const bf16_t*)(ws + WS_R1 + R1_CONCAT), (const bf16_t*)(ws + WS_WOUT), DM, DM}; pg8::StaticOrder S; S.init(MTOK, DM, F.G, (int)blockIdx.x);
+                pg8::GemmPlain g{(const bf16_t*)(ws + WS_R1 + R1_CONCAT), (const bf16_t*)(ws + WS_WOUT), DM, DM}; pg8::StaticOrder S; S.init(MTOK, DM, F.G, (int)blockIdx.x); S.ffn = CLS_OK;
                 constexpr int lp = layer > 0 ? layer - 1 : 0; pg8::EpiResidB<1> E{nullptr, nullptr, 0, STATS(1), a->in[22] + (size_t)lp * DM, a->in[23] + (size_t)lp * DM, (bf16_t*)(ws + WS_XB), PARTP, 0, F.lds};
                 pg8::gemm_phase(F.lds, F.wave, g, S, E);
-            } SEAM();
+            } if (CLS_OK) GSEAM(); else SEAM();
+            if (RUN(base + 7)) { PH(); if (CLS_OK) phase_finalize_cls(F, PARTP, STATS(0)); else phase_finalize(F, PARTP, STATS(0)); } if (CLS_OK) GSEAM(); else SEAM();
         }
 
         { constexpr int half = 0; constexpr int roff = half * (MTOK / NSPLIT);
 
                         if (RUN(base + 8 + 2 * half)) { PH();
                 pg8::GemmPlain g{(const bf16_t*)(ws + WS_XB) + (size_t)roff * DM, (const bf16_t*)(ws + WS_WFF1), DM, DM}; pg8::StaticOrder S; S.init(MTOK / NSPLIT, DFF, F.G, (int)blockIdx.x);
-                local_row_stats(F, S, PARTP, STATS(0), roff);
                 pg8::EpiSqRelu E{(bf16_t*)(ws + WS_R1 + R1_H), DFF, pg8::Fold{STATS(0) + 2 * (size_t)roff, CSBW(layer) + 16384, CSBW(layer) + 24576}};
                 pg8::gemm_phase(F.lds, F.wave, g, S, E);
             } GSEAM();
@@ -1425,7 +1429,6 @@
 
                         if (RUN(base + 8 + 2 * half)) { PH();
                 pg8::GemmPlain g{(const bf16_t*)(ws + WS_XB) + (size_t)roff * DM, (const bf16_t*)(ws + WS_WFF1), DM, DM}; pg8::StaticOrder S; S.init(MTOK / NSPLIT, DFF, F.G, (int)blockIdx.x);
-                local_row_stats(F, S, PARTP, STATS(0), roff);
                 pg8::EpiSqRelu E{(bf16_t*)(ws + WS_R1 + R1_H), DFF, pg8::Fold{STATS(0) + 2 * (size_t)roff, CSBW(layer) + 16384, CSBW(layer) + 24576}};
                 pg8::gemm_phase(F.lds, F.wave, g, S, E);
             } GSEAM();
```

Measured after the change: 16.37 ms, median of 2. No clear change (-0.9%).
